# Performance work log

Measured on AMD Instinct MI355X. Metric: run time of the kernel, lower is better.

The kernel has to match this reference:

```python
"""One inference step of a hybrid autoregressive decoder trunk (DEPTH layers), shared weights for a prompt group and a sample group.

Each layer is one adaLN-modulated pre-RMSNorm mixer sub-layer built from parallel head groups.
A single combined input projection feeds two groups:
  A: native sparse attention (NSA) with compressed, selected and sliding branches, QK-norm, NoPE.
  B: multi-scale retention (RetNet), computed chunkwise with rotary.
Each group has its own SiLU gate path. Outputs are concatenated into one output projection, followed by an adaLN-gated residual.

Inputs:
  x_prompt (BATCH, SEQ, D_MODEL), x_sample (DEC_BATCH, DEC_SEQ, D_MODEL)
  c_prompt (BATCH, D_MODEL), c_sample (DEC_BATCH, D_MODEL)
  cache_cmp (DEPTH, N_PHYS, PAGE_SIZE, 2, N_KV, HEAD_DIM): paged raw [k, v] rows of the compressed branch
  cache_slc (DEPTH, N_PHYS, PAGE_SIZE, 2, N_KV, HEAD_DIM): paged [k (k-normed), v] rows of the selection branch
  state_win (DEPTH, DEC_BATCH, min(WINDOW, PAST_LEN), 2, N_KV, HEAD_DIM): last rows of the sliding branch
  state_ret (DEPTH, DEC_BATCH, N_RET_HEADS, DK_RET, DV_RET): retention recurrent state
  page_table (DEC_BATCH, PAST_LEN // PAGE_SIZE) int32; N_PHYS = 1.25 * DEC_BATCH * PAST_LEN // PAGE_SIZE
  weights, each with a leading DEPTH axis

Returns (y_prompt, y_sample, p_cmp, p_slc, p_win, p_ret, s_cmp, s_slc, s_win, s_ret):
  y_prompt (BATCH, SEQ, D_MODEL), y_sample (DEC_BATCH, DEC_SEQ, D_MODEL)
  p_cmp, p_slc (DEPTH, BATCH, SEQ, 2, N_KV, HEAD_DIM): new rows for the paged caches
  p_win (DEPTH, BATCH, min(WINDOW, SEQ), 2, N_KV, HEAD_DIM)
  p_ret (DEPTH, BATCH, N_RET_HEADS, DK_RET, DV_RET)
  s_cmp, s_slc (DEPTH, DEC_BATCH, DEC_SEQ, 2, N_KV, HEAD_DIM)
  s_win (DEPTH, DEC_BATCH, min(WINDOW, min(WINDOW, PAST_LEN) + DEC_SEQ), 2, N_KV, HEAD_DIM)
  s_ret (DEPTH, DEC_BATCH, N_RET_HEADS, DK_RET, DV_RET)
"""
import math
import jax
import jax.numpy as jnp
from jax import lax
import numpy as np

D_MODEL = 1024
BATCH = 4
SEQ = 4096
DEPTH = 1
DEC_BATCH = 32
DEC_SEQ = 1
PAST_LEN = 16384
PAGE_SIZE = 128

D_MIX = D_MODEL
HEAD_DIM = 64
D_NSA = D_MIX // 2
N_HEADS = D_NSA // HEAD_DIM
N_KV = N_HEADS // 4
HPG = N_HEADS // N_KV
CMP_BLOCK = 32
CMP_STRIDE = 16
CMP_HIDDEN = HEAD_DIM
SEL_BLOCK = 64
TOP_N = 16
WINDOW = 512
Q_BLOCK = 128
D_RET = D_MIX - D_NSA
N_RET_HEADS = 4
DV_RET = D_RET // N_RET_HEADS
DK_RET = DV_RET // 2
RET_CHUNK = 128
ROPE_BASE = 10000.0
EPS = 1e-6
NEG = -1e30
FORCE = 1e4
KV_W = N_KV * HEAD_DIM
COLS = (D_NSA, KV_W, KV_W, KV_W, KV_W, KV_W, KV_W, 3 * N_HEADS, D_NSA,
        N_RET_HEADS * DK_RET, N_RET_HEADS * DK_RET, D_RET, D_RET)
D_IN = sum(COLS)
SPLITS = tuple(int(v) for v in np.cumsum(COLS)[:-1])


def rmsnorm(x, g):
    xf = x.astype(jnp.float32)
    y = xf * lax.rsqrt(jnp.mean(xf * xf, axis=-1, keepdims=True) + EPS)
    return (y * g.astype(jnp.float32)).astype(x.dtype)


def masked_softmax(s, mask):
    p = jax.nn.softmax(jnp.where(mask, s, NEG), axis=-1)
    return jnp.where(mask, p, 0.0)


def rotary(x, pos):
    xf = x.astype(jnp.float32)
    half = xf.shape[-1] // 2
    freqs = ROPE_BASE ** (-jnp.arange(half, dtype=jnp.float32) / half)
    ang = pos.astype(jnp.float32)[:, None] * freqs[None, :]
    cos = jnp.cos(ang)[None, :, None, :]
    sin = jnp.sin(ang)[None, :, None, :]
    x1, x2 = xf[..., :half], xf[..., half:]
    return jnp.concatenate([x1 * cos - x2 * sin, x1 * sin + x2 * cos], axis=-1)


def pad_rows(x, mult):
    extra = (-x.shape[1]) % mult
    return jnp.pad(x, ((0, 0), (0, extra)) + ((0, 0),) * (x.ndim - 2))


def gather_pages(cache, page_table):
    rows = cache[page_table]
    return rows.reshape(page_table.shape[0], -1, *cache.shape[2:])


def compress(x, pe, w1, w2):
    b, l = x.shape[:2]
    n_chunk = l // CMP_STRIDE
    span = CMP_BLOCK // CMP_STRIDE
    n_cmp = n_chunk - span + 1
    ch = x.reshape(b, n_chunk, CMP_STRIDE, N_KV, HEAD_DIM)
    blocks = jnp.concatenate([ch[:, o:o + n_cmp] for o in range(span)], axis=2)
    h = jax.nn.silu(jnp.einsum('bnlgd,ldf->bngf', blocks + pe[:, None, :], w1))
    return jnp.einsum('bngf,fd->bngd', h, w2)


def nsa_block(q, q_pos, kc, vc, ks_blk, vs_blk, kw, vw, kw_pos, gates):
    '''q (B,Q,G,HPG,HD); q_pos (Q,); kc/vc (B,NC,G,HD); ks_blk/vs_blk (B,NS,SEL_BLOCK,G,HD);
    kw/vw (B,W,G,HD) with positions kw_pos (W,); gates (B,Q,G,HPG,3). Returns (B,Q,G,HPG,HD) float32.'''
    f32 = jnp.float32
    scale = HEAD_DIM ** -0.5
    q = q.astype(f32)
    b, nq = q.shape[:2]
    n_cmp, n_sel = kc.shape[1], ks_blk.shape[1]
    t = q_pos[:, None]
    c_end = jnp.arange(n_cmp, dtype=jnp.int32) * CMP_STRIDE + CMP_BLOCK - 1
    c_mask = (c_end[None, :] <= t)[None, :, None, None, :]
    s_c = jnp.einsum('bqghd,bngd->bqghn', q, kc.astype(f32)) * scale
    p_c = masked_softmax(s_c, c_mask)
    o_c = jnp.einsum('bqghn,bngd->bqghd', p_c, vc.astype(f32))
    ratio = SEL_BLOCK // CMP_STRIDE
    span = CMP_BLOCK // CMP_STRIDE
    imp = jnp.pad(p_c.sum(axis=3), ((0, 0), (0, 0), (0, 0), (span - 1, ratio * n_sel - n_cmp)))
    imp_t = imp[..., span - 1:span - 1 + ratio * n_sel]
    for n in range(1, span):
        imp_t = imp_t + imp[..., span - 1 - n:span - 1 - n + ratio * n_sel]
    imp_s = imp_t.reshape(b, nq, N_KV, n_sel, ratio).sum(axis=-1)
    blk = jnp.arange(n_sel, dtype=jnp.int32)[None, :]
    jt = (q_pos // SEL_BLOCK)[:, None]
    s_valid = blk * SEL_BLOCK <= t
    forced = (blk == 0) | (blk == jt) | (blk == jt - 1)
    score = jnp.where(s_valid[None, :, None, :], jnp.where(forced[None, :, None, :], FORCE, imp_s), NEG)
    k_eff = min(TOP_N, n_sel)
    _, idx = lax.top_k(score, k_eff)
    b_i = jnp.arange(b)[:, None, None, None]
    g_i = jnp.arange(N_KV)[None, None, :, None]
    ks_sel = ks_blk.transpose(0, 3, 1, 2, 4)[b_i, g_i, idx]
    vs_sel = vs_blk.transpose(0, 3, 1, 2, 4)[b_i, g_i, idx]
    kpos = idx[..., None] * SEL_BLOCK + jnp.arange(SEL_BLOCK, dtype=jnp.int32)
    s_mask = (kpos <= q_pos[None, :, None, None, None]).reshape(b, nq, N_KV, 1, k_eff * SEL_BLOCK)
    s_s = jnp.einsum('bqghd,bqgksd->bqghks', q, ks_sel.astype(f32)) * scale
    s_s = s_s.reshape(b, nq, N_KV, HPG, k_eff * SEL_BLOCK)
    p_s = masked_softmax(s_s, s_mask).reshape(b, nq, N_KV, HPG, k_eff, SEL_BLOCK)
    o_s = jnp.einsum('bqghks,bqgksd->bqghd', p_s, vs_sel.astype(f32))
    kp = kw_pos[None, :]
    w_mask = ((kp <= t) & (kp > t - WINDOW) & (kp >= 0))[None, :, None, None, :]
    s_w = jnp.einsum('bqghd,bwgd->bqghw', q, kw.astype(f32)) * scale
    p_w = masked_softmax(s_w, w_mask)
    o_w = jnp.einsum('bqghw,bwgd->bqghd', p_w, vw.astype(f32))
    g = gates.astype(f32)
    return g[..., 0:1] * o_c + g[..., 1:2] * o_s + g[..., 2:3] * o_w


def retention(q, k, v, s0):
    '''Chunkwise retention, exact per-token causal. q,k (B,L,H,DK), v (B,L,H,DV), s0 (B,H,DK,DV); float32.'''
    b, l = q.shape[:2]
    cl = math.gcd(l, RET_CHUNK)
    n = l // cl
    log_g = jnp.log(1.0 - 2.0 ** (-5.0 - jnp.arange(N_RET_HEADS, dtype=jnp.float32)))
    i = jnp.arange(cl, dtype=jnp.float32)
    diff = i[:, None] - i[None, :]
    d_in = jnp.where(diff >= 0, jnp.exp(log_g[:, None, None] * jnp.maximum(diff, 0.0)), 0.0)
    xi = jnp.exp(log_g[None, :] * (i[:, None] + 1.0))
    zeta = jnp.exp(log_g[None, :] * (cl - 1.0 - i[:, None]))
    g_c = jnp.exp(log_g * cl)

    def chunks(a):
        return a.reshape(b, n, cl, *a.shape[2:]).swapaxes(0, 1)

    def step(s, inp):
        qc, kc, vc = inp
        a = jnp.einsum('bihd,bjhd->bhij', qc, kc) * d_in
        o = jnp.einsum('bhij,bjhe->bihe', a, vc) + jnp.einsum('bihd,bhde->bihe', qc, s) * xi[None, :, :, None]
        s = s * g_c[None, :, None, None] + jnp.einsum('bjhd,bjhe->bhde', kc * zeta[None, :, :, None], vc)
        return s, o

    s, o = lax.scan(step, s0, (chunks(q), chunks(k), chunks(v)))
    return o.swapaxes(0, 1).reshape(b, l, N_RET_HEADS, DV_RET), s


def mix_inputs(x, c, g_norm, w_ada, b_ada, w_in, g_q, g_ks, g_kw):
    b, l = x.shape[:2]
    shift, scale, gate = jnp.split(jax.nn.silu(c) @ w_ada + b_ada, 3, axis=-1)
    h = rmsnorm(x, g_norm) * (1.0 + scale[:, None, :]) + shift[:, None, :]
    q, kc, vc, ks, vs, kw, vw, br, g_a, rq, rk, rv, g_r = jnp.split(h @ w_in, SPLITS, axis=-1)

    def kv(a):
        return a.reshape(b, l, N_KV, HEAD_DIM)

    q = rmsnorm(q.reshape(b, l, N_HEADS, HEAD_DIM), g_q).reshape(b, l, N_KV, HPG, HEAD_DIM)
    br = jax.nn.sigmoid(br).reshape(b, l, N_KV, HPG, 3)
    return (gate, q, kv(kc), kv(vc), rmsnorm(kv(ks), g_ks), kv(vs), rmsnorm(kv(kw), g_kw), kv(vw), br, g_a,
            rq.reshape(b, l, N_RET_HEADS, DK_RET), rk.reshape(b, l, N_RET_HEADS, DK_RET),
            rv.reshape(b, l, N_RET_HEADS, DV_RET), g_r)


def mix_outputs(x, gate, o_nsa, g_a, o_ret, g_r, g_ret, w_out):
    b, l = x.shape[:2]
    y_a = o_nsa.reshape(b, l, D_NSA).astype(x.dtype) * jax.nn.silu(g_a)
    y_r = rmsnorm(o_ret, g_ret).reshape(b, l, D_RET).astype(x.dtype) * jax.nn.silu(g_r)
    return x + gate[:, None, :] * (jnp.concatenate([y_a, y_r], axis=-1) @ w_out)


def prompt_layer(x, c, W):
    (g_norm, w_ada, b_ada, w_in, g_q, g_kc, g_ks, g_kw, pe_ck, w_ck1, w_ck2,
     pe_cv, w_cv1, w_cv2, g_ret, w_out) = W
    b, l = x.shape[:2]
    pos = jnp.arange(l, dtype=jnp.int32)
    (gate, q, kc_raw, vc_raw, ks, vs, kw, vw, br, g_a, rq, rk, rv, g_r) = mix_inputs(
        x, c, g_norm, w_ada, b_ada, w_in, g_q, g_ks, g_kw)
    kc = rmsnorm(compress(kc_raw, pe_ck, w_ck1, w_ck2), g_kc)
    vc = compress(vc_raw, pe_cv, w_cv1, w_cv2)
    ks_blk = ks.reshape(b, l // SEL_BLOCK, SEL_BLOCK, N_KV, HEAD_DIM)
    vs_blk = vs.reshape(b, l // SEL_BLOCK, SEL_BLOCK, N_KV, HEAD_DIM)
    pad_w = ((0, 0), (WINDOW, 0), (0, 0), (0, 0))
    kw_pad = jnp.pad(kw, pad_w)
    vw_pad = jnp.pad(vw, pad_w)
    qb = min(Q_BLOCK, l)

    def q_block(i):
        s0 = i * qb
        return nsa_block(lax.dynamic_slice_in_dim(q, s0, qb, axis=1),
                         s0 + jnp.arange(qb, dtype=jnp.int32), kc, vc, ks_blk, vs_blk,
                         lax.dynamic_slice_in_dim(kw_pad, s0, WINDOW + qb, axis=1),
                         lax.dynamic_slice_in_dim(vw_pad, s0, WINDOW + qb, axis=1),
                         s0 - WINDOW + jnp.arange(WINDOW + qb, dtype=jnp.int32),
                         lax.dynamic_slice_in_dim(br, s0, qb, axis=1))

    o_nsa = lax.map(q_block, jnp.arange(l // qb, dtype=jnp.int32))
    o_nsa = o_nsa.swapaxes(0, 1).reshape(b, l, N_KV, HPG, HEAD_DIM)
    s_init = jnp.zeros((b, N_RET_HEADS, DK_RET, DV_RET), jnp.float32)
    o_ret, s_ret = retention(rotary(rq, pos), rotary(rk, pos) * DK_RET ** -0.5, rv.astype(jnp.float32), s_init)
    y = mix_outputs(x, gate, o_nsa, g_a, o_ret, g_r, g_ret, w_out)
    keep = min(WINDOW, l)
    return y, (jnp.stack([kc_raw, vc_raw], axis=2), jnp.stack([ks, vs], axis=2),
               jnp.stack([kw[:, l - keep:], vw[:, l - keep:]], axis=2), s_ret.astype(x.dtype))


def sample_layer(x, c, cache_cmp, cache_slc, state_win, state_ret, page_table, W):
    (g_norm, w_ada, b_ada, w_in, g_q, g_kc, g_ks, g_kw, pe_ck, w_ck1, w_ck2,
     pe_cv, w_cv1, w_cv2, g_ret, w_out) = W
    b, l = x.shape[:2]
    pos = PAST_LEN + jnp.arange(l, dtype=jnp.int32)
    (gate, q, kc_raw, vc_raw, ks, vs, kw, vw, br, g_a, rq, rk, rv, g_r) = mix_inputs(
        x, c, g_norm, w_ada, b_ada, w_in, g_q, g_ks, g_kw)
    new_cmp = jnp.stack([kc_raw, vc_raw], axis=2)
    new_slc = jnp.stack([ks, vs], axis=2)
    full_cmp = pad_rows(jnp.concatenate(
        [gather_pages(cache_cmp, page_table).astype(x.dtype), new_cmp], axis=1), CMP_STRIDE)
    kc = rmsnorm(compress(full_cmp[:, :, 0], pe_ck, w_ck1, w_ck2), g_kc)
    vc = compress(full_cmp[:, :, 1], pe_cv, w_cv1, w_cv2)
    full_slc = pad_rows(jnp.concatenate(
        [gather_pages(cache_slc, page_table).astype(x.dtype), new_slc], axis=1), SEL_BLOCK)
    slc_blk = full_slc.reshape(b, -1, SEL_BLOCK, 2, N_KV, HEAD_DIM)
    wb = state_win.shape[1]
    win = jnp.concatenate([state_win.astype(x.dtype), jnp.stack([kw, vw], axis=2)], axis=1)
    win_pos = PAST_LEN - wb + jnp.arange(wb + l, dtype=jnp.int32)
    o_nsa = nsa_block(q, pos, kc, vc, slc_blk[:, :, :, 0], slc_blk[:, :, :, 1],
                      win[:, :, 0], win[:, :, 1], win_pos, br)
    o_ret, s_ret = retention(rotary(rq, pos), rotary(rk, pos) * DK_RET ** -0.5,
                             rv.astype(jnp.float32), state_ret.astype(jnp.float32))
    y = mix_outputs(x, gate, o_nsa, g_a, o_ret, g_r, g_ret, w_out)
    keep = min(WINDOW, wb + l)
    return y, (new_cmp, new_slc, win[:, wb + l - keep:], s_ret.astype(x.dtype))


def setup_inputs(seed: int = 0) -> dict:
    key = jax.random.key(seed)
    k = jax.random.split(key, 25)
    n_pages = PAST_LEN // PAGE_SIZE
    n_used = DEC_BATCH * n_pages
    n_phys = n_used + n_used // 4
    win_len = min(WINDOW, PAST_LEN)

    def nrm(kk, shape, s):
        return s * jax.random.normal(kk, shape, jnp.float32)

    def gain(kk, n):
        return 1.0 + nrm(kk, (DEPTH, n), 0.01)

    kv_page = (DEPTH, n_phys, PAGE_SIZE, 2, N_KV, HEAD_DIM)
    page_table = jax.random.permutation(k[8], n_phys)[:n_used].reshape(DEC_BATCH, n_pages).astype(jnp.int32)
    return {
        'x_prompt': nrm(k[0], (BATCH, SEQ, D_MODEL), 1.0),
        'x_sample': nrm(k[1], (DEC_BATCH, DEC_SEQ, D_MODEL), 1.0),
        'c_prompt': nrm(k[2], (BATCH, D_MODEL), 1.0),
        'c_sample': nrm(k[3], (DEC_BATCH, D_MODEL), 1.0),
        'cache_cmp': nrm(k[4], kv_page, 1.0),
        'cache_slc': nrm(k[5], kv_page, 1.0),
        'state_win': nrm(k[6], (DEPTH, DEC_BATCH, win_len, 2, N_KV, HEAD_DIM), 1.0),
        'state_ret': nrm(k[7], (DEPTH, DEC_BATCH, N_RET_HEADS, DK_RET, DV_RET), 0.5),
        'page_table': page_table,
        'g_norm': gain(k[9], D_MODEL),
        'w_ada': nrm(k[10], (DEPTH, D_MODEL, 3 * D_MODEL), 0.5 * D_MODEL ** -0.5),
        'b_ada': nrm(k[11], (DEPTH, 3 * D_MODEL), 0.02),
        'w_in': nrm(k[12], (DEPTH, D_MODEL, D_IN), D_MODEL ** -0.5),
        'g_q': gain(k[13], HEAD_DIM),
        'g_kc': gain(k[14], HEAD_DIM),
        'g_ks': gain(k[15], HEAD_DIM),
        'g_kw': gain(k[16], HEAD_DIM),
        'pe_ck': nrm(k[17], (DEPTH, CMP_BLOCK, HEAD_DIM), 0.1),
        'w_ck1': nrm(k[18], (DEPTH, CMP_BLOCK, HEAD_DIM, CMP_HIDDEN), (CMP_BLOCK * HEAD_DIM) ** -0.5),
        'w_ck2': nrm(k[19], (DEPTH, CMP_HIDDEN, HEAD_DIM), CMP_HIDDEN ** -0.5),
        'pe_cv': nrm(k[20], (DEPTH, CMP_BLOCK, HEAD_DIM), 0.1),
        'w_cv1': nrm(k[21], (DEPTH, CMP_BLOCK, HEAD_DIM, CMP_HIDDEN), (CMP_BLOCK * HEAD_DIM) ** -0.5),
        'w_cv2': nrm(k[22], (DEPTH, CMP_HIDDEN, HEAD_DIM), CMP_HIDDEN ** -0.5),
        'g_ret': gain(k[23], DV_RET),
        'w_out': nrm(k[24], (DEPTH, D_MIX, D_MODEL), D_MIX ** -0.5),
    }


def reference(x_prompt, x_sample, c_prompt, c_sample, cache_cmp, cache_slc, state_win, state_ret, page_table,
              g_norm, w_ada, b_ada, w_in, g_q, g_kc, g_ks, g_kw, pe_ck, w_ck1, w_ck2, pe_cv, w_cv1, w_cv2,
              g_ret, w_out):
    xp, xs = x_prompt, x_sample
    new_p, new_s = [], []
    for li in range(DEPTH):
        W = (g_norm[li], w_ada[li], b_ada[li], w_in[li], g_q[li], g_kc[li], g_ks[li], g_kw[li],
             pe_ck[li], w_ck1[li], w_ck2[li], pe_cv[li], w_cv1[li], w_cv2[li], g_ret[li], w_out[li])
        xp, st_p = prompt_layer(xp, c_prompt, W)
        xs, st_s = sample_layer(xs, c_sample, cache_cmp[li], cache_slc[li], state_win[li], state_ret[li],
                                page_table, W)
        new_p.append(st_p)
        new_s.append(st_s)

    def stack(group, j):
        return jnp.stack([st[j] for st in group])

    return (xp, xs, stack(new_p, 0), stack(new_p, 1), stack(new_p, 2), stack(new_p, 3),
            stack(new_s, 0), stack(new_s, 1), stack(new_s, 2), stack(new_s, 3))
```

## Files before the change

### kernel.hip

```cpp
#include <hip/hip_runtime.h>
#include <stdint.h>
#include <stdio.h>

namespace {
typedef unsigned short bf16_t;
typedef short bf16x8 __attribute__((ext_vector_type(8)));
typedef float f32x4 __attribute__((ext_vector_type(4)));

constexpr int D_MODEL = 1024, BATCH = 4, SEQ = 4096, DEC_BATCH = 32, PAST = 16384;
constexpr int NPAGES = 128, NPHYS = 5120;
constexpr int TP = BATCH * SEQ;
constexpr int R = TP + DEC_BATCH;
constexpr int RPAD = 16640;
constexpr int D_IN = 3352, NPAD = 3584;
constexpr int C_Q = 0, C_KC = 512, C_KS = 768, C_KW = 1024, C_BR = 1280, C_GA = 1304, C_RQ = 1816, C_RK = 2072, C_RV = 2328, C_GR = 2840;
constexpr float EPS = 1e-6f;
constexpr int NT = 512;
constexpr int LDS_BYTES = 147456 + 64;

struct Params {
    const float *x_prompt, *x_sample, *c_prompt, *c_sample, *cache_cmp, *cache_slc, *state_win, *state_ret;
    const int* page_table;
    const float *g_norm, *w_ada, *b_ada, *w_in, *g_q, *g_kc, *g_ks, *g_kw, *pe_ck, *w_ck1, *w_ck2, *pe_cv, *w_cv1, *w_cv2, *g_ret, *w_out;
    float *y, *p_cmp, *p_slc, *p_win, *p_ret, *s_cmp, *s_slc, *s_win, *s_ret;
    unsigned* bar;
    float* mod;
    bf16_t* bt_in;
    bf16_t* bt_out;
    bf16_t* H;
    float* praw;
    bf16_t* qn;
    bf16_t *kcr, *vcr, *ks, *vs, *kw, *vw;
    float* gates;
    bf16_t *ga, *gr;
    bf16_t *rq, *rk;
    bf16_t* rv;
    bf16_t *kc, *vc;
    bf16_t *kcs, *vcs;
    bf16_t* yar;
    float *sloc, *spre;
    float* oret;
    bf16_t* w1p;
    bf16_t* w2t;
    float* b1;
    float *seamA, *seamB;
    float* attb;
    float *ropec, *ropes;
};

__device__ __forceinline__ int tile_src(int pn) { return pn <= 4 ? pn * 256 : pn == 13 ? 1280 : 1304 + (pn - 5) * 256; }
__device__ __forceinline__ bf16_t f2bf(float f) { unsigned u = __float_as_uint(f); u += 0x7fffu + ((u >> 16) & 1u); return (bf16_t)(u >> 16); }
__device__ __forceinline__ float bf2f(bf16_t h) { return __uint_as_float(((unsigned)h) << 16); }
__device__ __forceinline__ float wave_sum(float v) {
#pragma unroll
    for (int o = 1; o < 64; o <<= 1) v += __shfl_xor(v, o);
    return v;
}
__device__ __forceinline__ float wave_max(float v) {
#pragma unroll
    for (int o = 1; o < 64; o <<= 1) v = fmaxf(v, __shfl_xor(v, o));
    return v;
}
__device__ __forceinline__ float silu(float v) { return v / (1.f + __expf(-v)); }
__device__ __forceinline__ float sigmoidf(float v) { return 1.f / (1.f + __expf(-v)); }
__device__ __forceinline__ int opaque_tid() { int t = threadIdx.x; asm volatile("" : "+v"(t)); return t; }
typedef __bf16 bf16x2_t __attribute__((ext_vector_type(2)));
typedef float f32x2_t __attribute__((ext_vector_type(2)));
__device__ __forceinline__ unsigned cvt_pk_bf16(float lo, float hi) { const f32x2_t v = {lo, hi}; return __builtin_bit_cast(unsigned, __builtin_convertvector(v, bf16x2_t)); }
#define WSYNC() asm volatile("s_waitcnt lgkmcnt(0)" ::: "memory")

__device__ __forceinline__ void load8(const bf16_t* p, float (&f)[8]) {
    uint4 u = *(const uint4*)p;
    f[0] = __uint_as_float(u.x << 16); f[1] = __uint_as_float(u.x & 0xffff0000u);
    f[2] = __uint_as_float(u.y << 16); f[3] = __uint_as_float(u.y & 0xffff0000u);
    f[4] = __uint_as_float(u.z << 16); f[5] = __uint_as_float(u.z & 0xffff0000u);
    f[6] = __uint_as_float(u.w << 16); f[7] = __uint_as_float(u.w & 0xffff0000u);
}
__device__ __forceinline__ void load8(const float* p, float (&f)[8]) {
    float4 a = *(const float4*)p, b = *(const float4*)(p + 4);
    f[0] = a.x; f[1] = a.y; f[2] = a.z; f[3] = a.w; f[4] = b.x; f[5] = b.y; f[6] = b.z; f[7] = b.w;
}
__device__ __forceinline__ float load1(const bf16_t* p) { return bf2f(*p); }
__device__ __forceinline__ float load1(const float* p) { return *p; }


#define XB_TMO      128
#define XB_XCNT(j)  (256  + 64 * (j))
#define XB_XSUB(j)  (1280 + 64 * (j))
#define XB_XGEN(j)  (2304 + 64 * (j))
#define XB_TOP      3328
#define XB_TOPGEN   3392
#define XCD_BAR_WORDS 3456
#define XB_SPIN_CAP (1u << 18)
#define LAS __attribute__((address_space(3)))
__device__ __forceinline__ unsigned xb_ld(unsigned* p)              { return __hip_atomic_load(p, __ATOMIC_RELAXED, __HIP_MEMORY_SCOPE_AGENT); }
__device__ __forceinline__ unsigned xb_add(unsigned* p, unsigned v) { return __hip_atomic_fetch_add(p, v, __ATOMIC_RELAXED, __HIP_MEMORY_SCOPE_AGENT); }
__device__ __forceinline__ unsigned xb_xcc_id() { return (unsigned)__builtin_amdgcn_s_getreg((3 << 11) | 20) & 0xFu; }
#define XB_SPIN(cond, bar) do { unsigned _sp = 0; while (cond) { __builtin_amdgcn_s_sleep(1); \
    if ((++_sp & 255u) == 0u) { if (xb_ld(&(bar)[XB_TMO])) break; if (_sp > XB_SPIN_CAP) { atomicAdd(&(bar)[XB_TMO], 1u); break; } } } } while (0)
struct XcdBarrier { unsigned* bar; unsigned x; volatile LAS unsigned* st; };
__device__ __forceinline__ XcdBarrier xcd_barrier_post(unsigned* bar, volatile LAS unsigned* st) {
    XcdBarrier b; b.bar = bar; b.x = xb_xcc_id(); b.st = st;
    if (threadIdx.x == 0) (void)xb_add(&bar[XB_XCNT(b.x)], 1u);
    return b;
}
__device__ __forceinline__ void xcd_barrier_complete(unsigned* bar, unsigned x, unsigned& nloc, unsigned& nx) {
    const unsigned G = gridDim.x * gridDim.y * gridDim.z;
    unsigned sum, cnt, mine, sp = 0u;
    for (;;) {
        sum = 0u; cnt = 0u; mine = 0u;
#pragma unroll
        for (unsigned j = 0; j < 16; ++j) { const unsigned c = xb_ld(&bar[XB_XCNT(j)]); sum += c; cnt += (c > 0u) ? 1u : 0u; mine = (j == x) ? c : mine; }
        if (sum == G) break;
        __builtin_amdgcn_s_sleep(1);
        if ((++sp & 255u) == 0u) { if (xb_ld(&bar[XB_TMO])) break; if (sp > XB_SPIN_CAP) { atomicAdd(&bar[XB_TMO], 1u); break; } }
    }
    nloc = mine > 0u ? mine : 1u; nx = cnt > 0u ? cnt : 1u;
}
__device__ __forceinline__ void xcd_barrier(const XcdBarrier& b) {
    asm volatile("s_waitcnt vmcnt(0)" ::: "memory");
    __syncthreads();
    if (threadIdx.x == 0) {
        unsigned* bar = b.bar;
        __builtin_amdgcn_s_waitcnt(0);
        unsigned nloc = b.st[0], nx = b.st[1];
        if (nloc == 0u) { xcd_barrier_complete(bar, b.x, nloc, nx); b.st[0] = nloc; b.st[1] = nx; }
        const unsigned old = xb_add(&bar[XB_XSUB(b.x)], 1u);
        const unsigned gen = old / nloc;
        if (old + 1u == (gen + 1u) * nloc) {
            __builtin_amdgcn_fence(__ATOMIC_RELEASE, "agent");
            asm volatile("s_waitcnt vmcnt(0)" ::: "memory");
            const unsigned og = xb_add(&bar[XB_TOP], 1u);
            const unsigned tg = og / nx;
            if (og + 1u == (tg + 1u) * nx) xb_add(&bar[XB_TOPGEN], 1u);
            else XB_SPIN(xb_ld(&bar[XB_TOPGEN]) == tg, bar);
            __builtin_amdgcn_fence(__ATOMIC_ACQUIRE, "agent");
            xb_add(&bar[XB_XGEN(b.x)], 1u);
            asm volatile("s_waitcnt vmcnt(0)" ::: "memory");
        } else {
            XB_SPIN(xb_ld(&bar[XB_XGEN(b.x)]) == gen, bar);
            __builtin_amdgcn_fence(__ATOMIC_ACQUIRE, "agent");
            asm volatile("s_waitcnt vmcnt(0)" ::: "memory");
        }
    }
    __syncthreads();
}


__device__ __forceinline__ void wg_signal(unsigned* ctr, bool need_release) {
    asm volatile("s_waitcnt vmcnt(0)" ::: "memory");
    __syncthreads();
    if (threadIdx.x == 0) {
        if (need_release) { __builtin_amdgcn_fence(__ATOMIC_RELEASE, "agent"); asm volatile("s_waitcnt vmcnt(0)" ::: "memory"); }
        (void)__hip_atomic_fetch_add(ctr, 1u, __ATOMIC_RELAXED, __HIP_MEMORY_SCOPE_AGENT);
    }
}
__device__ __forceinline__ void wg_wait(unsigned* ctr, unsigned target, unsigned* tmo) {
    if (threadIdx.x == 0) {
        unsigned sp = 0;
        while (__hip_atomic_load(ctr, __ATOMIC_RELAXED, __HIP_MEMORY_SCOPE_AGENT) < target) {
            __builtin_amdgcn_s_sleep(2);
            if (++sp > (1u << 22)) { atomicAdd(tmo, 1u); break; }
        }
        __builtin_amdgcn_fence(__ATOMIC_ACQUIRE, "agent");
        asm volatile("s_waitcnt vmcnt(0)" ::: "memory");
    }
    __syncthreads();
}
__device__ __forceinline__ void p0_adaln(const Params& p, char* lds, int bid, int nblk) {
    float* sc = (float*)lds;
    float* red = (float*)(lds + 73728);
    const int tid = opaque_tid(), lane = tid & 63, wave = tid >> 6;
    for (int item = bid; item < 96; item += nblk) {
        const int cb = item >> 1, r0 = (item & 1) * 18;
        __syncthreads();
        for (int i = tid; i < 18 * 1024; i += NT) {
            const int row = r0 + (i >> 10), k = i & 1023;
            sc[i] = silu(row < 4 ? p.c_prompt[row * 1024 + k] : p.c_sample[(row - 4) * 1024 + k]);
        }
        __syncthreads();
        const int j = cb * 64 + lane;
        float acc[18];
#pragma unroll
        for (int r = 0; r < 18; ++r) acc[r] = 0.f;
        const int k0 = wave * 128;
#pragma unroll 2
        for (int k = k0; k < k0 + 128; k += 4) {
            const float w0 = p.w_ada[(size_t)k * 3072 + j], w1 = p.w_ada[(size_t)(k + 1) * 3072 + j], w2 = p.w_ada[(size_t)(k + 2) * 3072 + j], w3 = p.w_ada[(size_t)(k + 3) * 3072 + j];
#pragma unroll
            for (int r = 0; r < 18; ++r) { const float4 s = *(const float4*)(sc + r * 1024 + k); acc[r] += s.x * w0 + s.y * w1 + s.z * w2 + s.w * w3; }
        }
#pragma unroll
        for (int r = 0; r < 18; ++r) red[(wave * 18 + r) * 64 + lane] = acc[r];
        __syncthreads();
        for (int i = tid; i < 18 * 64; i += NT) {
            const int r = i >> 6, l = i & 63;
            float s = 0.f;
#pragma unroll
            for (int w = 0; w < 8; ++w) s += red[(w * 18 + r) * 64 + l];
            __hip_atomic_store(&p.mod[(r0 + r) * 3072 + cb * 64 + l], s + p.b_ada[cb * 64 + l], __ATOMIC_RELAXED, __HIP_MEMORY_SCOPE_AGENT);
        }
        wg_signal(p.bar + 3520, false);
    }
}

__device__ __forceinline__ void transpose_item(const float* W, int K, int N, bf16_t* WT, float* scr, int item, int lane, int nblkN) {
    const int kb = item / nblkN, nb = item % nblkN, k0 = kb * 64, n0 = nb * 64;
    float tv[64];
#pragma unroll
    for (int kk = 0; kk < 64; ++kk) tv[kk] = (n0 + lane < N) ? W[(size_t)(k0 + kk) * N + n0 + lane] : 0.f;
#pragma unroll
    for (int kk = 0; kk < 64; ++kk) scr[kk * 65 + lane] = tv[kk];
    WSYNC();
    for (int nn = 0; nn < 64; ++nn) WT[(size_t)(n0 + nn) * K + k0 + lane] = f2bf(scr[lane * 65 + nn]);
    WSYNC();
}
__device__ __forceinline__ void p0_weights(const Params& p, char* lds, int bid, int nblk) {
    const int tid = opaque_tid(), lane = tid & 63, wave = tid >> 6;
    float* scr = (float*)lds + wave * (64 * 65);
    const int gw = bid * 8 + wave, ngw = nblk * 8;
    constexpr int I_IN = 16 * 112, I_OUT = 16 * 16;
    for (int it = gw; it < I_IN + I_OUT; it += ngw) {
        if (it < I_IN) {
            const int kb = it / 112, nb = it % 112, k0 = kb * 64, n0 = nb * 32;
            const int pn = n0 >> 8, pl = n0 & 255, bj = pl >> 7, wc = (pl >> 5) & 3;
            const int cb = tile_src(pn) + wc * 64 + bj * 32;
            const int lim = pn == 13 ? 1304 : D_IN;
            float tv[32];
#pragma unroll
            for (int i = 0; i < 32; ++i) { const int kk = 2 * i + (lane >> 5), c = cb + (lane & 31); tv[i] = c < lim ? p.w_in[(size_t)(k0 + kk) * D_IN + c] : 0.f; }
#pragma unroll
            for (int i = 0; i < 32; ++i) scr[(2 * i + (lane >> 5)) * 33 + (lane & 31)] = tv[i];
            WSYNC();
            const int c8 = lane & 7;
            for (int j = 0; j < 4; ++j) {
                const int n = (lane >> 3) + 8 * j; const float* s = scr + (8 * c8) * 33 + n;
                uint4 o; o.x = cvt_pk_bf16(s[0], s[33]); o.y = cvt_pk_bf16(s[66], s[99]); o.z = cvt_pk_bf16(s[132], s[165]); o.w = cvt_pk_bf16(s[198], s[231]);
                *(uint4*)(p.bt_in + (size_t)(n0 + n) * 1024 + k0 + 8 * c8) = o;
            }
            WSYNC();
        } else transpose_item(p.w_out, 1024, 1024, p.bt_out, scr, it - I_IN, lane, 16);
    }
    const size_t gt = (size_t)bid * NT + tid, ngt = (size_t)nblk * NT;
    for (size_t i = gt; i < (size_t)4097 * 32; i += ngt) {
        const int pi = (int)(i >> 5), fi = (int)i & 31;
        const float ang = (float)(pi < 4096 ? pi : PAST) * powf(10000.f, -(float)fi / 32.f);
        float sn, cs; sincosf(ang, &sn, &cs);
        p.ropec[i] = cs; p.ropes[i] = sn;
    }
    if (bid == (nblk > 200 ? 200 : 0) && wave == 0) {
        const float gq = wave_max(fabsf(p.g_q[lane])), gc = wave_max(fabsf(p.g_kc[lane])), gs = wave_max(fabsf(p.g_ks[lane])), gw = wave_max(fabsf(p.g_kw[lane]));
        if (lane == 0) { const float k = 8.f * 1.03f * 1.44269504088896f * gq; p.attb[0] = k * gc; p.attb[1] = k * gs; p.attb[2] = k * gw; p.attb[3] = 0.f; }
    }
    for (size_t i = gt; i < (size_t)2 * 128 * 1024; i += ngt) {
        const int kv = (int)(i >> 17), n = (int)(i >> 10) & 127, kp = (int)i & 1023;
        const int ks = kp >> 5, G = (kp >> 3) & 3, j = kp & 7;
        const int k = ks * 32 + 16 * (j >> 2) + 4 * G + (j & 3);
        const int l = (k >> 6) + (n >= 64 ? 16 : 0), d = k & 63, f = n & 63;
        p.w1p[i] = f2bf((kv ? p.w_cv1 : p.w_ck1)[(size_t)(l * 64 + d) * 64 + f]);
    }
    for (size_t i = gt; i < (size_t)2 * 64 * 64; i += ngt) {
        const int kv = (int)(i >> 12), d = (int)(i >> 6) & 63, f = (int)i & 63;
        p.w2t[i] = f2bf((kv ? p.w_cv2 : p.w_ck2)[f * 64 + d]);
    }
    for (int o = bid * 8 + wave; o < 128; o += nblk * 8) {
        const int kv = o >> 6, f = o & 63;
        const float* w1 = kv ? p.w_cv1 : p.w_ck1; const float* pe = kv ? p.pe_cv : p.pe_ck;
        float s = 0.f;
        for (int k = lane; k < 2048; k += 64) s += pe[k] * w1[(size_t)k * 64 + f];
        s = wave_sum(s);
        if (lane == 0) p.b1[o] = s;
    }
    for (size_t i = gt; i < (size_t)2 * 8 * 64; i += ngt) {
        const int which = (int)(i >> 9), bg = (int)(i >> 6) & 7, d = (int)i & 63;
        (which ? p.vc : p.kc)[((size_t)bg * 256 + 255) * 64 + d] = 0;
    }
    for (size_t i = gt; i < (size_t)32 * 511 * 64; i += ngt) {
        const int b = (int)(i / (511 * 64)), rem = (int)(i % (511 * 64));
        const float4 v = *(const float4*)(p.state_win + (size_t)b * 512 * 256 + 256 + (size_t)rem * 4);
        *(float4*)(p.s_win + (size_t)b * 512 * 256 + (size_t)rem * 4) = v;
    }
}

__device__ __forceinline__ void p1_norm(const Params& p, char* lds, int bid, int nblk) {
    const int tid = opaque_tid(), lane = tid & 63, wave = tid >> 6;
    volatile int* slot = (volatile int*)(lds + 147456 + 16);
    for (;;) {
        __syncthreads();
        if (tid == 0) *slot = (int)__hip_atomic_fetch_add(p.bar + 3456 + 32, 1u, __ATOMIC_RELAXED, __HIP_MEMORY_SCOPE_AGENT);
        __syncthreads();
        const int chunk = *slot;
        if (chunk * 32 >= R) break;
      float4 xn[4];
      { const int r = chunk * 32 + wave;
        if (r < R) { const float* xr = r < TP ? p.x_prompt + (size_t)r * 1024 : p.x_sample + (size_t)(r - TP) * 1024;
#pragma unroll
          for (int j = 0; j < 4; ++j) xn[j] = *(const float4*)(xr + j * 256 + lane * 4); } }
      for (int r = chunk * 32 + wave; r < R && r < chunk * 32 + 32; r += 8) {
        const int mrow = r < TP ? (r >> 12) : 4 + (r - TP);
        const float* shift = p.mod + mrow * 3072, *scale = shift + 1024;
        float4 v[4], g[4], sc[4], sh[4]; float ss = 0.f;
#pragma unroll
        for (int j = 0; j < 4; ++j) { v[j] = xn[j]; const int c = j * 256 + lane * 4; g[j] = *(const float4*)(p.g_norm + c); sc[j] = *(const float4*)(scale + c); sh[j] = *(const float4*)(shift + c); }
        { const int rn = r + 8;
          if (rn < R && rn < chunk * 32 + 32) { const float* xr = rn < TP ? p.x_prompt + (size_t)rn * 1024 : p.x_sample + (size_t)(rn - TP) * 1024;
#pragma unroll
            for (int j = 0; j < 4; ++j) xn[j] = *(const float4*)(xr + j * 256 + lane * 4); } }
#pragma unroll
        for (int j = 0; j < 4; ++j) ss += v[j].x * v[j].x + v[j].y * v[j].y + v[j].z * v[j].z + v[j].w * v[j].w;
        const float rs = rsqrtf(wave_sum(ss) * (1.f / 1024.f) + EPS);
#pragma unroll
        for (int j = 0; j < 4; ++j) {
            const int c = j * 256 + lane * 4;
            ushort4 o;
            o.x = f2bf(v[j].x * rs * g[j].x * (1.f + sc[j].x) + sh[j].x);
            o.y = f2bf(v[j].y * rs * g[j].y * (1.f + sc[j].y) + sh[j].y);
            o.z = f2bf(v[j].z * rs * g[j].z * (1.f + sc[j].z) + sh[j].z);
            o.w = f2bf(v[j].w * rs * g[j].w * (1.f + sc[j].w) + sh[j].w);
            *(ushort4*)(p.H + (size_t)r * 1024 + c) = o;
        }
      }
    }
}

constexpr int BM = 256, BK = 64, HALF = 128, HT = HALF * BK;
__device__ __forceinline__ int lds_byte(int r, int c) {
    int st = (r >> 4) * 2 + (c >> 5), rr = r & 15, cc = c & 31, ob = rr * 64 + cc * 2;
    return st * 1024 + (ob ^ (((ob >> 9) & 1) << 5));
}
__device__ __forceinline__ void stage_rc(int b, int& Rr, int& Cc) {
    int st = b / 1024, sb = b % 1024, swz = sb ^ (((sb >> 9) & 1) << 5);
    Rr = (st >> 1) * 16 + swz / 64; Cc = (st & 1) * 32 + (swz % 64) / 2;
}

template <class Epi>
__device__ __forceinline__ void gemm_phase(const bf16_t* __restrict__ A, const bf16_t* __restrict__ Bt, int nM, int nN, int K, char* lds, int bid, int nblk, const Epi& epi) {
    bf16_t* shm = (bf16_t*)lds;
#define SA(b, h) (shm + ((b) * 2 + (h)) * HT)
#define SB(b, h) (shm + (4 + (b) * 2 + (h)) * HT)
#define STAGE_X(T, P, BASE, br, kt) do { long _g = (long)(br) * K + (long)(kt) * BK; \
    for (int _i = 0; _i < 2; ++_i) { int _b = (T) * 16 + _i * 8192; int _r, _c; stage_rc(_b, _r, _c); \
      __builtin_amdgcn_global_load_lds((const unsigned*)(BASE + _g + (long)_r * K + _c), \
        (__attribute__((address_space(3))) unsigned*)((char*)(P) + _b), 16, 0, 0); } } while (0)
#define STAGE(P, BASE, br, kt) STAGE_X(tz0, P, BASE, br, kt)
#define LDA(dst, b, h) for (int m = 0; m < 4; ++m) for (int k = 0; k < 2; ++k) \
    dst[m][k] = *reinterpret_cast<const bf16x8*>((char*)SA(b, h) + lds_byte(wr * 64 + m * 16 + fr, k * 32 + fq * 8))
#define LDB(dst, b, h) for (int n = 0; n < 2; ++n) for (int k = 0; k < 2; ++k) \
    dst[n][k] = *reinterpret_cast<const bf16x8*>((char*)SB(b, h) + lds_byte(wc * 32 + n * 16 + fr, k * 32 + fq * 8))
#define MMA(ai, bj, At, Bt_) do { __builtin_amdgcn_s_setprio(1); \
    for (int m = 0; m < 4; ++m) for (int n = 0; n < 2; ++n) for (int k = 0; k < 2; ++k) \
      acc[ai][bj][m][n] = __builtin_amdgcn_mfma_f32_16x16x32_bf16(Bt_[n][k], At[m][k], acc[ai][bj][m][n], 0, 0, 0); \
    __builtin_amdgcn_s_setprio(0); } while (0)
#define WAIT_V(n) asm volatile("s_waitcnt vmcnt(" #n ")" ::: "memory")
#define WAIT_L(n) asm volatile("s_waitcnt lgkmcnt(" #n ")" ::: "memory")
#define BAR __builtin_amdgcn_s_barrier()
#define SCHED __builtin_amdgcn_sched_barrier(0)
    const int nwg = nM * nN;
    for (int tile = bid; tile < nwg; tile += nblk) {
        const int pm = tile / nN, pn = tile % nN;
        const int brow = pm * BM, bcol = pn * BM;
        int tz0 = threadIdx.x; asm volatile("" : "+v"(tz0));
        int wid = tz0 >> 6, lane = tz0 & 63, wr = wid >> 2, wc = wid & 3, fr = lane & 15, fq = lane >> 4;
        f32x4 acc[2][2][4][2] = {};
        bf16x8 At[4][2], B0[2][2], B1[2][2];
        const int nt = K / BK;
        STAGE(SB(0, 0), Bt, bcol, 0); STAGE(SA(0, 0), A, brow, 0);
        STAGE(SB(0, 1), Bt, bcol + HALF, 0); STAGE(SA(0, 1), A, brow + HALF, 0);
        if (wr == 1) BAR;
        WAIT_V(4); BAR;
        STAGE(SB(1, 0), Bt, bcol, 1); STAGE(SA(1, 0), A, brow, 1); STAGE(SB(1, 1), Bt, bcol + HALF, 1);
        WAIT_V(6); BAR;
        for (int t = 0; t < nt - 2; t += 2) {
            LDB(B0, 0, 0); SCHED; LDA(At, 0, 0); STAGE(SA(1, 1), A, brow + HALF, t + 1);
            WAIT_L(8); BAR; WAIT_L(0); MMA(0, 0, At, B0); BAR; SCHED;
            LDB(B1, 0, 1); STAGE(SB(0, 0), Bt, bcol, t + 2);
            BAR; WAIT_L(0); MMA(0, 1, At, B1); BAR;
            LDA(At, 0, 1); STAGE(SA(0, 0), A, brow, t + 2);
            BAR; WAIT_L(0); MMA(1, 0, At, B0); BAR; SCHED;
            STAGE(SB(0, 1), Bt, bcol + HALF, t + 2);
            WAIT_V(6); BAR; MMA(1, 1, At, B1); BAR;
            LDB(B0, 1, 0); SCHED; LDA(At, 1, 0); STAGE(SA(0, 1), A, brow + HALF, t + 2);
            WAIT_L(8); BAR; WAIT_L(0); MMA(0, 0, At, B0); BAR; SCHED;
            LDB(B1, 1, 1); STAGE(SB(1, 0), Bt, bcol, t + 3);
            BAR; WAIT_L(0); MMA(0, 1, At, B1); BAR;
            LDA(At, 1, 1); STAGE(SA(1, 0), A, brow, t + 3);
            BAR; WAIT_L(0); MMA(1, 0, At, B0); BAR; SCHED;
            STAGE(SB(1, 1), Bt, bcol + HALF, t + 3);
            WAIT_V(6); BAR; MMA(1, 1, At, B1); BAR;
        }
        int tz = threadIdx.x; asm volatile("" : "+v"(tz)); wid = tz >> 6; lane = tz & 63; wr = wid >> 2; wc = wid & 3; fr = lane & 15; fq = lane >> 4;
        { LDB(B0, 0, 0); WAIT_V(0); LDA(At, 0, 0); STAGE_X(tz, SA(1, 1), A, brow + HALF, nt - 1);
          BAR; WAIT_L(0); MMA(0, 0, At, B0); BAR;
          LDB(B1, 0, 1); BAR; WAIT_L(0); MMA(0, 1, At, B1); BAR;
          LDA(At, 0, 1); WAIT_V(4); BAR; WAIT_L(0); MMA(1, 0, At, B0); MMA(1, 1, At, B1); BAR; }
        { LDB(B0, 1, 0); LDA(At, 1, 0); WAIT_V(2); BAR; WAIT_L(0); MMA(0, 0, At, B0); BAR;
          LDB(B1, 1, 1); WAIT_V(0); BAR; WAIT_L(0); MMA(0, 1, At, B1); BAR;
          LDA(At, 1, 1); BAR; WAIT_L(0); MMA(1, 0, At, B0); MMA(1, 1, At, B1); BAR; }
        if (wr == 0) BAR;
        epi(acc, brow, bcol, wr, wc, fr, fq);
    }
#undef SA
#undef SB
#undef STAGE_X
#undef STAGE
#undef LDA
#undef LDB
#undef MMA
}

struct EpiOut {
    const Params* p;
    __device__ __forceinline__ void operator()(const f32x4 (&acc)[2][2][4][2], int brow, int bcol, int wr, int wc, int fr, int fq) const {
        const float* gate = p->mod + (brow >> 12) * 3072 + 2048;
        float4 gv[2][2];
#pragma unroll
        for (int bj = 0; bj < 2; ++bj)
#pragma unroll
            for (int nt = 0; nt < 2; ++nt) gv[bj][nt] = *(const float4*)(gate + bcol + bj * HALF + wc * 32 + nt * 16 + 4 * fq);
        float4 xv[2][2][2];
#define EPO_LOAD(buf, rg) do { const float* _x = p->x_prompt + (size_t)(brow + ((rg) >> 2) * HALF + wr * 64 + ((rg) & 3) * 16 + fr) * 1024 + bcol + wc * 32 + 4 * fq; \
        xv[buf][0][0] = *(const float4*)(_x); xv[buf][0][1] = *(const float4*)(_x + 16); xv[buf][1][0] = *(const float4*)(_x + HALF); xv[buf][1][1] = *(const float4*)(_x + HALF + 16); } while (0)
        EPO_LOAD(0, 0);
#pragma unroll
        for (int rg = 0; rg < 8; ++rg) {
            const int ai = rg >> 2, mt = rg & 3, cur = rg & 1;
            if (rg + 1 < 8) EPO_LOAD(cur ^ 1, rg + 1);
            float* yr = p->y + (size_t)(brow + ai * HALF + wr * 64 + mt * 16 + fr) * 1024 + bcol + wc * 32 + 4 * fq;
#pragma unroll
            for (int bj = 0; bj < 2; ++bj)
#pragma unroll
                for (int nt = 0; nt < 2; ++nt) {
                    float4 o; o.x = xv[cur][bj][nt].x + gv[bj][nt].x * acc[ai][bj][mt][nt][0]; o.y = xv[cur][bj][nt].y + gv[bj][nt].y * acc[ai][bj][mt][nt][1];
                    o.z = xv[cur][bj][nt].z + gv[bj][nt].z * acc[ai][bj][mt][nt][2]; o.w = xv[cur][bj][nt].w + gv[bj][nt].w * acc[ai][bj][mt][nt][3];
                    *(float4*)(yr + bj * HALF + nt * 16) = o;
                }
        }
#undef EPO_LOAD
    }
};

struct EpiIn {
    const Params* p;
    __device__ __forceinline__ void operator()(const f32x4 (&acc)[2][2][4][2], int brow, int bcol, int wr, int wc, int fr, int fq) const {
        const int pn = bcol >> 8;
        const Params& P = *p;
        const bool normt = pn <= 1 || ((pn == 3 || pn == 4) && wc < 2);
        float4 g4h[2][2];
        { const float* gn = pn <= 1 ? P.g_q : pn == 3 ? P.g_ks : P.g_kw;
#pragma unroll
          for (int bj = 0; bj < 2; ++bj)
#pragma unroll
            for (int nt = 0; nt < 2; ++nt) g4h[bj][nt] = normt ? *(const float4*)(gn + bj * 32 + nt * 16 + 4 * fq) : make_float4(1.f, 1.f, 1.f, 1.f); }
#pragma unroll
        for (int ai = 0; ai < 2; ++ai)
#pragma unroll
            for (int mt = 0; mt < 4; ++mt) {
                const int r = brow + ai * HALF + wr * 64 + mt * 16 + fr;
                const bool rowok = r < R;
                const bool isp = r < TP;
                const int b = isp ? (r >> 12) : (r - TP), t = isp ? (r & 4095) : 0, pidx = isp ? t : 4096;
                f32x4 v[2][2];
#pragma unroll
                for (int bj = 0; bj < 2; ++bj)
#pragma unroll
                    for (int nt = 0; nt < 2; ++nt) v[bj][nt] = acc[ai][bj][mt][nt];
                if (normt) {
                    float ss = 0.f;
#pragma unroll
                    for (int bj = 0; bj < 2; ++bj)
#pragma unroll
                        for (int nt = 0; nt < 2; ++nt)
#pragma unroll
                            for (int rg = 0; rg < 4; ++rg) ss += v[bj][nt][rg] * v[bj][nt][rg];
                    ss += __shfl_xor(ss, 16); ss += __shfl_xor(ss, 32);
                    const float rs = rsqrtf(ss * (1.f / 64.f) + EPS);
#pragma unroll
                    for (int bj = 0; bj < 2; ++bj)
#pragma unroll
                        for (int nt = 0; nt < 2; ++nt) {
                            const float4 g4 = g4h[bj][nt];
                            v[bj][nt][0] *= rs * g4.x; v[bj][nt][1] *= rs * g4.y; v[bj][nt][2] *= rs * g4.z; v[bj][nt][3] *= rs * g4.w;
                        }
                }
                if (!rowok) continue;
                if (pn == 7 || pn == 8) {
                    const float lgm = __log2f(1.f - exp2f(-5.f - (float)wc)) * (float)((isp ? t : PAST) & 127);
                    const float sc = pn == 7 ? exp2f(lgm) : 0.125f * exp2f(-lgm);
#pragma unroll
                    for (int nt = 0; nt < 2; ++nt) {
                        const float4 c4 = *(const float4*)(P.ropec + (size_t)pidx * 32 + nt * 16 + 4 * fq), s4 = *(const float4*)(P.ropes + (size_t)pidx * 32 + nt * 16 + 4 * fq);
                        const f32x4 x1 = v[0][nt], x2 = v[1][nt];
                        v[0][nt][0] = (x1[0] * c4.x - x2[0] * s4.x) * sc; v[1][nt][0] = (x1[0] * s4.x + x2[0] * c4.x) * sc;
                        v[0][nt][1] = (x1[1] * c4.y - x2[1] * s4.y) * sc; v[1][nt][1] = (x1[1] * s4.y + x2[1] * c4.y) * sc;
                        v[0][nt][2] = (x1[2] * c4.z - x2[2] * s4.z) * sc; v[1][nt][2] = (x1[2] * s4.z + x2[2] * c4.z) * sc;
                        v[0][nt][3] = (x1[3] * c4.w - x2[3] * s4.w) * sc; v[1][nt][3] = (x1[3] * s4.w + x2[3] * c4.w) * sc;
                    }
                }
                if (pn == 5 || pn == 6 || pn == 11 || pn == 12) {
#pragma unroll
                    for (int bj = 0; bj < 2; ++bj)
#pragma unroll
                        for (int nt = 0; nt < 2; ++nt)
#pragma unroll
                            for (int rg = 0; rg < 4; ++rg) v[bj][nt][rg] = silu(v[bj][nt][rg]);
                }
                bf16_t* bdst = nullptr; float* fdst = nullptr;
                if (pn <= 1) bdst = P.qn + (size_t)r * 512 + (pn * 4 + wc) * 64;
                else if (pn == 2) fdst = (isp ? P.p_cmp + (size_t)r * 256 : P.s_cmp + (size_t)b * 256) + wc * 64;
                else if (pn == 3) { fdst = (isp ? P.p_slc + (size_t)r * 256 : P.s_slc + (size_t)b * 256) + wc * 64;
                                    if (isp) bdst = (wc < 2 ? P.ks : P.vs) + ((size_t)(b * 2 + (wc & 1)) * SEQ + t) * 64; }
                else if (pn == 4) { fdst = isp ? (t >= SEQ - 512 ? P.p_win + ((size_t)b * 512 + (t - (SEQ - 512))) * 256 + wc * 64 : nullptr) : P.s_win + ((size_t)b * 512 + 511) * 256 + wc * 64;
                                    if (isp) bdst = (wc < 2 ? P.kw : P.vw) + ((size_t)(b * 2 + (wc & 1)) * SEQ + t) * 64; }
                else if (pn == 5 || pn == 6) bdst = P.ga + (size_t)r * 512 + (pn - 5) * 256 + wc * 64;
                else if (pn == 7) bdst = P.rq + (size_t)r * 256 + wc * 64;
                else if (pn == 8) bdst = P.rk + (size_t)r * 256 + wc * 64;
                else if (pn == 9 || pn == 10) bdst = P.rv + (size_t)r * 512 + (pn - 9) * 256 + wc * 64;
                else if (pn == 11 || pn == 12) bdst = P.gr + (size_t)r * 512 + (pn - 11) * 256 + wc * 64;
                if (pn == 13) {
                    if (wc == 0) {
                        float* gd = P.gates + (size_t)r * 24;
                        { float4 o; o.x = sigmoidf(v[0][0][0]); o.y = sigmoidf(v[0][0][1]); o.z = sigmoidf(v[0][0][2]); o.w = sigmoidf(v[0][0][3]); *(float4*)(gd + 4 * fq) = o; }
                        if (fq < 2) { float4 o; o.x = sigmoidf(v[0][1][0]); o.y = sigmoidf(v[0][1][1]); o.z = sigmoidf(v[0][1][2]); o.w = sigmoidf(v[0][1][3]); *(float4*)(gd + 16 + 4 * fq) = o; }
                    }
                    continue;
                }
#pragma unroll
                for (int bj = 0; bj < 2; ++bj)
#pragma unroll
                    for (int nt = 0; nt < 2; ++nt) {
                        const int cl = bj * 32 + nt * 16 + 4 * fq;
                        if (fdst) { float4 o; o.x = v[bj][nt][0]; o.y = v[bj][nt][1]; o.z = v[bj][nt][2]; o.w = v[bj][nt][3]; *(float4*)(fdst + cl) = o; }
                        if (bdst) { uint2 o; o.x = cvt_pk_bf16(v[bj][nt][0], v[bj][nt][1]); o.y = cvt_pk_bf16(v[bj][nt][2], v[bj][nt][3]); *(uint2*)(bdst + cl) = o; }
                    }
            }
    }
};

__device__ __forceinline__ void p3_rows(const Params& p, int bid, int nblk) {
    const int tid = opaque_tid(), lane = tid & 63, wave = tid >> 6;
    for (int r = bid * 8 + wave; r < R; r += nblk * 8) {
        const float* pr = p.praw + (size_t)r * NPAD;
        const bool isp = r < TP;
        const int b = isp ? (r >> 12) : (r - TP), t = isp ? (r & 4095) : 0;
        const int pos = isp ? t : PAST;
        {
            const float gq = p.g_q[lane];
            for (int hh = 0; hh < 8; ++hh) {
                const float v = pr[C_Q + hh * 64 + lane];
                const float rs = rsqrtf(wave_sum(v * v) * (1.f / 64.f) + EPS);
                p.qn[(size_t)r * 512 + hh * 64 + lane] = f2bf(v * rs * gq);
            }
        }
        float* o_cmp = isp ? p.p_cmp + (size_t)r * 256 : p.s_cmp + (size_t)b * 256;
        float* o_slc = isp ? p.p_slc + (size_t)r * 256 : p.s_slc + (size_t)b * 256;
        float* o_win = isp ? (t >= SEQ - 512 ? p.p_win + ((size_t)b * 512 + (t - (SEQ - 512))) * 256 : nullptr) : p.s_win + ((size_t)b * 512 + 511) * 256;
        for (int j = 0; j < 4; ++j) {
            const int g = j & 1;
            const size_t cidx = ((size_t)(b * 2 + g) * SEQ + t) * 64 + lane;
            {
                const float v = pr[C_KC + j * 64 + lane];
                o_cmp[j * 64 + lane] = v;
                if (isp) { if (j < 2) p.kcr[cidx] = f2bf(v); else p.vcr[cidx] = f2bf(v); }
            }
            {
                float v = pr[C_KS + j * 64 + lane];
                if (j < 2) { const float rs = rsqrtf(wave_sum(v * v) * (1.f / 64.f) + EPS); v = v * rs * p.g_ks[lane]; }
                o_slc[j * 64 + lane] = v;
                if (isp) { if (j < 2) p.ks[cidx] = f2bf(v); else p.vs[cidx] = f2bf(v); }
            }
            {
                float v = pr[C_KW + j * 64 + lane];
                if (j < 2) { const float rs = rsqrtf(wave_sum(v * v) * (1.f / 64.f) + EPS); v = v * rs * p.g_kw[lane]; }
                if (o_win) o_win[j * 64 + lane] = v;
                if (isp) { if (j < 2) p.kw[cidx] = f2bf(v); else p.vw[cidx] = f2bf(v); }
            }
        }
        if (lane < 24) p.gates[(size_t)r * 24 + lane] = sigmoidf(pr[C_BR + lane]);
        for (int i = 0; i < 8; ++i) {
            p.ga[(size_t)r * 512 + i * 64 + lane] = f2bf(silu(pr[C_GA + i * 64 + lane]));
            p.gr[(size_t)r * 512 + i * 64 + lane] = f2bf(silu(pr[C_GR + i * 64 + lane]));
            p.rv[(size_t)r * 512 + i * 64 + lane] = f2bf(pr[C_RV + i * 64 + lane]);
        }
        {
            const int i = lane & 31;
            const float freq = powf(10000.f, -(float)i / 32.f);
            const float ang = (float)pos * freq;
            float sn, cs; sincosf(ang, &sn, &cs);
            for (int hh = 0; hh < 4; ++hh) {
                const float a = pr[C_RQ + hh * 64 + lane], ao = pr[C_RQ + hh * 64 + (lane ^ 32)];
                const float kq = pr[C_RK + hh * 64 + lane], ko = pr[C_RK + hh * 64 + (lane ^ 32)];
                const float oq = lane < 32 ? a * cs - ao * sn : ao * sn + a * cs;
                const float ok = lane < 32 ? kq * cs - ko * sn : ko * sn + kq * cs;
                const float lgm = __log2f(1.f - exp2f(-5.f - (float)hh)) * (float)(pos & 127);
                p.rq[(size_t)r * 256 + hh * 64 + lane] = f2bf(oq * exp2f(lgm));
                p.rk[(size_t)r * 256 + hh * 64 + lane] = f2bf(ok * 0.125f * exp2f(-lgm));
            }
        }
    }
}

typedef unsigned u32x4 __attribute__((ext_vector_type(4)));

struct CmpTile {
    int active;
    int b, c0;
    int seam_idx;
    int is_sample;
};

__device__ __forceinline__ void cmp_second_layer(const Params& p, int kv, const f32x4 (&pre)[4], bf16_t* hb  , const bf16_t* w2s  , bf16_t* dst  , int lane) {
    const int fr = lane & 15, G = lane >> 4;
#pragma unroll
    for (int nt = 0; nt < 4; ++nt)
#pragma unroll
        for (int r = 0; r < 4; ++r) hb[(G * 4 + r) * 64 + nt * 16 + fr] = f2bf(silu(pre[nt][r]));
    WSYNC();
    bf16x8 hf[2];
#pragma unroll
    for (int ks = 0; ks < 2; ++ks) hf[ks] = *(const bf16x8*)(hb + fr * 64 + ks * 32 + G * 8);
    f32x4 out[4];
#pragma unroll
    for (int nt = 0; nt < 4; ++nt) {
        out[nt] = (f32x4){0.f, 0.f, 0.f, 0.f};
#pragma unroll
        for (int ks = 0; ks < 2; ++ks) {
            const bf16x8 wf = *(const bf16x8*)(w2s + (nt * 16 + fr) * 64 + ks * 32 + G * 8);
            out[nt] = __builtin_amdgcn_mfma_f32_16x16x32_bf16(hf[ks], wf, out[nt], 0, 0, 0);
        }
    }
    WSYNC();
    float rs[4] = {1.f, 1.f, 1.f, 1.f};
    if (kv == 0) {
#pragma unroll
        for (int r = 0; r < 4; ++r) {
            float ss = 0.f;
#pragma unroll
            for (int nt = 0; nt < 4; ++nt) ss += out[nt][r] * out[nt][r];
            ss += __shfl_xor(ss, 1); ss += __shfl_xor(ss, 2); ss += __shfl_xor(ss, 4); ss += __shfl_xor(ss, 8);
            rs[r] = rsqrtf(ss * (1.f / 64.f) + EPS);
        }
    }
#pragma unroll
    for (int nt = 0; nt < 4; ++nt) {
        const float gk = kv == 0 ? p.g_kc[nt * 16 + fr] : 1.f;
#pragma unroll
        for (int r = 0; r < 4; ++r) {
            const int row = G * 4 + r;
            if (row < 15) dst[(size_t)row * 64 + nt * 16 + fr] = f2bf(out[nt][r] * rs[r] * gk);
        }
    }
}

__device__ __forceinline__ void compress_setup(const Params& p, char* lds, int kv) {
    const int tid = opaque_tid();
    const float* w1 = kv ? p.w_cv1 : p.w_ck1; const float* pe = kv ? p.pe_cv : p.pe_ck; const float* w2 = kv ? p.w_cv2 : p.w_ck2;
    bf16_t* w2s = (bf16_t*)(lds + 32768); float* b1s = (float*)(lds + 40960); float* part = (float*)(lds + 41216);
    __syncthreads();
    for (int i = tid; i < 4096; i += NT) { const int f = i >> 6, d = i & 63; w2s[d * 64 + f] = f2bf(w2[i]); }
    {
      const int fq4 = tid & 15, ks32 = tid >> 4;
      const float* wp = w1 + (size_t)ks32 * 64 * 64 + 4 * fq4; const float* pp = pe + ks32 * 64;
      float4 s = {0.f, 0.f, 0.f, 0.f};
#pragma unroll 16
      for (int k = 0; k < 64; ++k) { const float4 w = *(const float4*)(wp + (size_t)k * 64); const float pv = pp[k]; s.x += pv * w.x; s.y += pv * w.y; s.z += pv * w.z; s.w += pv * w.w; }
      *(float4*)(part + ks32 * 64 + 4 * fq4) = s; }
    __syncthreads();
    if (tid < 64) { float s = 0.f; for (int j = 0; j < 32; ++j) s += part[j * 64 + tid]; b1s[tid] = s; }
    __syncthreads();
}
template <bool PIN>
__device__ __forceinline__ void compress_pass(const Params& p, char* lds, int kv, const CmpTile& T) {
    const int tid = opaque_tid(), lane = tid & 63, wave = tid >> 6, fr = lane & 15, G = lane >> 4;
    char* ring = lds;
    bf16_t* hb = (bf16_t*)(lds + 16384) + wave * 1024;
    const float* abase[2];
#pragma unroll
    for (int i = 0; i < 2; ++i) {
        const int c = T.c0 + (fr & 7) + 8 * i;
        if (T.is_sample) { const int pg = p.page_table[T.b * NPAGES + (c >> 3)]; abase[i] = p.cache_cmp + (((size_t)pg * 128 + (c & 7) * 16) * 4 + kv * 2) * 64 + (fr >> 3) * 16 + G * 4; }
        else abase[i] = p.p_cmp + (((size_t)T.b * SEQ + (size_t)c * 16) * 4 + kv * 2) * 64 + (fr >> 3) * 16 + G * 4;
    }
    const bool lowl = fr < 8;
    const bf16_t* w2s = (const bf16_t*)(lds + 32768); const float* b1s = (const float*)(lds + 40960);
    const int wq_ = tid & 15, wkk = tid >> 4;
    const float* wsrc = (kv ? p.w_cv1 : p.w_ck1) + (size_t)wkk * 64 + 4 * wq_;
    const int wdst = (4 * wq_) * 64 + ((((wkk >> 2) & 3) ^ (wq_ & 3)) * 16) + (((wkk >> 4) * 4 + (wkk & 3)) * 2);
    f32x4 acc[2][8];
#pragma unroll
    for (int g = 0; g < 2; ++g)
#pragma unroll
        for (int nt = 0; nt < 8; ++nt) acc[g][nt] = (f32x4){0.f, 0.f, 0.f, 0.f};
    f32x4 wq[4][2]; f32x4 aq[4][2][2];
#define CMP_LOADW(u, s) do { const float* _w = wsrc + (((s) >> 1) * 64 + ((s) & 1) * 32) * 64; wq[u][0] = *(const f32x4*)(_w); wq[u][1] = *(const f32x4*)(_w + 65536); } while (0)
#define CMP_STOREW(slot, u) do { bf16_t* _r = (bf16_t*)(ring + (slot) * 8192 + wdst); \
        const unsigned _a = cvt_pk_bf16(wq[u][0][0], wq[u][0][1]), _b = cvt_pk_bf16(wq[u][0][2], wq[u][0][3]), _c = cvt_pk_bf16(wq[u][1][0], wq[u][1][1]), _d = cvt_pk_bf16(wq[u][1][2], wq[u][1][3]); \
        _r[0] = (bf16_t)_a; _r[32] = (bf16_t)(_a >> 16); _r[64] = (bf16_t)_b; _r[96] = (bf16_t)(_b >> 16); \
        _r[2048] = (bf16_t)_c; _r[2080] = (bf16_t)(_c >> 16); _r[2112] = (bf16_t)_d; _r[2144] = (bf16_t)(_d >> 16); } while (0)
#define CMP_LOADA(u, s) do { if (T.active) { const int _o = ((s) >> 1) * 256 + ((s) & 1) * 32; \
        aq[u][0][0] = __builtin_nontemporal_load((const f32x4*)(abase[0] + _o)); aq[u][0][1] = __builtin_nontemporal_load((const f32x4*)(abase[1] + _o)); \
        aq[u][1][0] = __builtin_nontemporal_load((const f32x4*)(abase[0] + _o + 64)); aq[u][1][1] = __builtin_nontemporal_load((const f32x4*)(abase[1] + _o + 64)); } } while (0)
#pragma unroll
    for (int u = 0; u < 4; ++u) { CMP_LOADW(u, u); CMP_LOADA(u, u); }
    CMP_STOREW(0, 0);
    __syncthreads();
#pragma unroll
    for (int s0 = 0; s0 < 32; s0 += 4) {
#pragma unroll
        for (int u = 0; u < 4; ++u) {
            const int s = s0 + u;
            CMP_STOREW((s + 1) & 1, (u + 1) & 3);
            bf16x8 af[2];
            if (T.active) {
#pragma unroll
                for (int g = 0; g < 2; ++g) {
                    u32x4 t;
                    f32x4 x0, x1;
#pragma unroll
                    for (int e = 0; e < 4; ++e) {
                        const float give = lowl ? aq[u][g][1][e] : aq[u][g][0][e];
                        const float recv = __builtin_bit_cast(float, __builtin_amdgcn_mov_dpp(__builtin_bit_cast(int, give), 0x128, 0xF, 0xF, true));
                        x0[e] = lowl ? aq[u][g][0][e] : recv; x1[e] = lowl ? recv : aq[u][g][1][e];
                    }
                    t[0] = cvt_pk_bf16(x0[0], x0[1]); t[1] = cvt_pk_bf16(x0[2], x0[3]);
                    t[2] = cvt_pk_bf16(x1[0], x1[1]); t[3] = cvt_pk_bf16(x1[2], x1[3]);
                    af[g] = __builtin_bit_cast(bf16x8, t);
                }
            }
            if (PIN) __builtin_amdgcn_sched_barrier(0);
            { const int sl = s + 4 < 32 ? s + 4 : 31; CMP_LOADW(u, sl); CMP_LOADA(u, sl); }
            if (PIN) __builtin_amdgcn_sched_barrier(0);
            if (T.active) {
                const char* slab = ring + (s & 1) * 8192;
#pragma unroll
                for (int nt = 0; nt < 8; ++nt) {
                    const int n = nt * 16 + fr;
                    const bf16x8 bfrag = *(const bf16x8*)(slab + n * 64 + ((G ^ ((n >> 2) & 3)) * 16));
                    acc[0][nt] = __builtin_amdgcn_mfma_f32_16x16x32_bf16(af[0], bfrag, acc[0][nt], 0, 0, 0);
                    acc[1][nt] = __builtin_amdgcn_mfma_f32_16x16x32_bf16(af[1], bfrag, acc[1][nt], 0, 0, 0);
                }
            }
            __syncthreads();
        }
    }
#undef CMP_LOADW
#undef CMP_STOREW
#undef CMP_LOADA
    if (!T.active) return;
#pragma unroll
    for (int g = 0; g < 2; ++g) {
        f32x4 pre[4];
#pragma unroll
        for (int nt = 0; nt < 4; ++nt) {
            const float bias = b1s[nt * 16 + fr];
            const float nb0 = __shfl_down(acc[g][4 + nt][0], 16);
            pre[nt][0] = acc[g][nt][0] + acc[g][4 + nt][1] + bias;
            pre[nt][1] = acc[g][nt][1] + acc[g][4 + nt][2] + bias;
            pre[nt][2] = acc[g][nt][2] + acc[g][4 + nt][3] + bias;
            pre[nt][3] = acc[g][nt][3] + nb0 + bias;
            if (T.seam_idx >= 0) {
                if (G == 3) p.seamA[((size_t)T.seam_idx * 2 + g) * 64 + nt * 16 + fr] = acc[g][nt][3];
                if (G == 0) p.seamB[((size_t)T.seam_idx * 2 + g) * 64 + nt * 16 + fr] = acc[g][4 + nt][0];
            }
        }
        bf16_t* dst = T.is_sample ? (kv ? p.vcs : p.kcs) + ((size_t)(T.b * 2 + g) * 1024 + T.c0) * 64
                                  : (kv ? p.vc : p.kc) + ((size_t)(T.b * 2 + g) * 256 + T.c0) * 64;
        cmp_second_layer(p, kv, pre, hb, w2s, dst, lane);
    }
}

__device__ __forceinline__ void compress_sample(const Params& p, char* lds, int bid, int nblk) {
    const int wave = opaque_tid() >> 6;
    int kv_set = -1;
    for (int pass = bid; pass < 512; pass += nblk) {
        const int P = pass & 7, kv = (pass >> 3) & 1, b = pass >> 4;
        CmpTile T; T.active = 1; T.b = b; T.c0 = P * 128 + wave * 16; T.is_sample = 1;
        T.seam_idx = (b * 2 + kv) * 64 + (T.c0 >> 4);
        if (kv != kv_set) { compress_setup(p, lds, kv); kv_set = kv; }
        __syncthreads();
        compress_pass<false>(p, lds, kv, T);
    }
}

__device__ __forceinline__ void compress_prompt_ksplit_item(const Params& p, char* lds, int item) {
    const int tid = opaque_tid(), lane = tid & 63, wave = tid >> 6, fr = lane & 15, G = lane >> 4;
    f32x4* part = (f32x4*)lds;
    {
        const int kv = item / 68, tile = item % 68, b = tile / 17, c0 = (tile % 17) * 15;
        const float* abase = p.p_cmp + (((size_t)b * SEQ + (size_t)(c0 + fr) * 16) * 4 + kv * 2) * 64 + G * 4;
        const bf16_t* wbase = p.w1p + ((size_t)kv * 128 + fr) * 1024 + G * 8;
        f32x4 acc[2][8];
#pragma unroll
        for (int g = 0; g < 2; ++g)
#pragma unroll
            for (int nt = 0; nt < 8; ++nt) acc[g][nt] = (f32x4){0.f, 0.f, 0.f, 0.f};
#pragma unroll
        for (int u = 0; u < 4; ++u) {
            const int s = wave * 4 + u;
            const float* a = abase + (s >> 1) * 256 + (s & 1) * 32;
            bf16x8 af[2];
#pragma unroll
            for (int g = 0; g < 2; ++g) {
                const f32x4 x0 = *(const f32x4*)(a + g * 64), x1 = *(const f32x4*)(a + g * 64 + 16);
                u32x4 t; t[0] = cvt_pk_bf16(x0[0], x0[1]); t[1] = cvt_pk_bf16(x0[2], x0[3]); t[2] = cvt_pk_bf16(x1[0], x1[1]); t[3] = cvt_pk_bf16(x1[2], x1[3]);
                af[g] = __builtin_bit_cast(bf16x8, t);
            }
#pragma unroll
            for (int nt = 0; nt < 8; ++nt) {
                const bf16x8 wf = *(const bf16x8*)(wbase + (size_t)nt * 16 * 1024 + s * 32);
                acc[0][nt] = __builtin_amdgcn_mfma_f32_16x16x32_bf16(af[0], wf, acc[0][nt], 0, 0, 0);
                acc[1][nt] = __builtin_amdgcn_mfma_f32_16x16x32_bf16(af[1], wf, acc[1][nt], 0, 0, 0);
            }
        }
        __syncthreads();
#pragma unroll
        for (int g = 0; g < 2; ++g)
#pragma unroll
            for (int nt = 0; nt < 8; ++nt) part[((wave * 2 + g) * 8 + nt) * 64 + lane] = acc[g][nt];
        __syncthreads();
        if (wave < 2) {
            const int g = wave;
            f32x4 tot[8];
#pragma unroll
            for (int nt = 0; nt < 8; ++nt) {
                tot[nt] = part[((0 * 2 + g) * 8 + nt) * 64 + lane];
#pragma unroll
                for (int w = 1; w < 8; ++w) tot[nt] += part[((w * 2 + g) * 8 + nt) * 64 + lane];
            }
            f32x4 pre[4];
#pragma unroll
            for (int nt = 0; nt < 4; ++nt) {
                const float bias = p.b1[kv * 64 + nt * 16 + fr];
                const float nb0 = __shfl_down(tot[4 + nt][0], 16);
                pre[nt][0] = tot[nt][0] + tot[4 + nt][1] + bias; pre[nt][1] = tot[nt][1] + tot[4 + nt][2] + bias;
                pre[nt][2] = tot[nt][2] + tot[4 + nt][3] + bias; pre[nt][3] = tot[nt][3] + nb0 + bias;
            }
            bf16_t* hb = (bf16_t*)(lds + 131072) + wave * 1024;
            bf16_t* dst = (kv ? p.vc : p.kc) + ((size_t)(b * 2 + g) * 256 + c0) * 64;
            cmp_second_layer(p, kv, pre, hb, p.w2t + (size_t)kv * 4096, dst, lane);
        }
        __syncthreads();
    }
}
__device__ __forceinline__ void compress_seams(const Params& p, int bid, int nblk) {
    const int tid = opaque_tid(), lane = tid & 63, wave = tid >> 6;
    if (bid < 0) return;
    for (int it = bid * 8 + wave; it < 32 * 2 * 2 * 63; it += nblk * 8) {
        const int Tt = it % 63, rest = it / 63, g = rest & 1, kv = (rest >> 1) & 1, b = rest >> 2;
        const size_t sa = ((size_t)((b * 2 + kv) * 64 + Tt) * 2 + g) * 64 + lane, sb = ((size_t)((b * 2 + kv) * 64 + Tt + 1) * 2 + g) * 64 + lane;
        const float h = silu(p.seamA[sa] + p.seamB[sb] + p.b1[kv * 64 + lane]);
        const float* w2 = kv ? p.w_cv2 : p.w_ck2;
        float o = 0.f;
        for (int f = 0; f < 64; ++f) o += bf2f(f2bf(__shfl(h, f))) * bf2f(f2bf(w2[f * 64 + lane]));
        if (kv == 0) { const float rs = rsqrtf(wave_sum(o * o) * (1.f / 64.f) + EPS); o = o * rs * p.g_kc[lane]; }
        ((kv ? p.vcs : p.kcs) + ((size_t)(b * 2 + g) * 1024 + 16 * Tt + 15) * 64)[lane] = f2bf(o);
    }
}
__device__ __forceinline__ void compress_prompt(const Params& p, char* lds, int bid, int nblk) {
    const int wave = opaque_tid() >> 6;
    for (int pass = bid; pass < 18; pass += nblk) {
        const int kv = pass / 9, pp = pass % 9, tile = pp * 8 + wave;
        CmpTile T; T.active = tile < 68; T.b = T.active ? tile / 17 : 0; T.c0 = T.active ? (tile % 17) * 15 : 0; T.is_sample = 0; T.seam_idx = -1;
        compress_setup(p, lds, kv);
        __syncthreads();
        compress_pass<false>(p, lds, kv, T);
    }
}

template <typename T>
__device__ __forceinline__ void attend64(const float* qs, float* pl, const T* kbase, const T* vbase, size_t stride, bool valid, int lane, float (&m)[4], float (&l)[4], float (&o)[4]) {
    float s[4] = {0.f, 0.f, 0.f, 0.f};
    if (valid) {
        const T* kr = kbase + (size_t)lane * stride;
        float kfa[8][8];
#pragma unroll
        for (int c = 0; c < 8; ++c) load8(kr + c * 8, kfa[c]);
#pragma unroll
        for (int c = 0; c < 8; ++c)
#pragma unroll
            for (int h = 0; h < 4; ++h)
#pragma unroll
                for (int j = 0; j < 8; ++j) s[h] += qs[h * 64 + c * 8 + j] * kfa[c][j];
    }
    const unsigned long long vm = __ballot(valid);
    if (vm == 0ull) return;
#pragma unroll
    for (int h = 0; h < 4; ++h) {
        const float sv = valid ? s[h] * 0.125f : -1e30f;
        const float mn = fmaxf(m[h], wave_max(sv));
        const float alpha = __expf(m[h] - mn);
        const float pv = valid ? __expf(sv - mn) : 0.f;
        l[h] = l[h] * alpha + wave_sum(pv); o[h] *= alpha; m[h] = mn;
        pl[h * 64 + lane] = pv;
    }
    WSYNC();
    const int kfirst = __ffsll((long long)vm) - 1;
#pragma unroll 16
    for (int kk = 0; kk < 64; ++kk) {
        const int kr = ((vm >> kk) & 1ull) ? kk : kfirst;
        const float vv = load1(vbase + (size_t)kr * stride + lane);
#pragma unroll
        for (int h = 0; h < 4; ++h) o[h] += pl[h * 64 + kk] * vv;
    }
    WSYNC();
}

__device__ __forceinline__ void cmp_branch(const float* qs, float* pl, float* ps, const bf16_t* kc, const bf16_t* vc, int n_c, int lane, float (&oc)[4]) {
    float m[4] = {-1e30f, -1e30f, -1e30f, -1e30f}, l[4] = {0.f, 0.f, 0.f, 0.f};
    for (int c0 = 0; c0 < n_c; c0 += 64) {
        const bool valid = c0 + lane < n_c;
        float s[4] = {0.f, 0.f, 0.f, 0.f};
        if (valid) {
            const bf16_t* kr = kc + (size_t)(c0 + lane) * 64;
#pragma unroll 2
            for (int c = 0; c < 8; ++c) {
                float kf[8]; load8(kr + c * 8, kf);
#pragma unroll
                for (int h = 0; h < 4; ++h)
#pragma unroll
                    for (int j = 0; j < 8; ++j) s[h] += qs[h * 64 + c * 8 + j] * kf[j];
            }
        }
#pragma unroll
        for (int h = 0; h < 4; ++h) {
            const float sv = valid ? s[h] * 0.125f : -1e30f;
            const float mn = fmaxf(m[h], wave_max(sv));
            const float pv = valid ? __expf(sv - mn) : 0.f;
            l[h] = l[h] * __expf(m[h] - mn) + wave_sum(pv); m[h] = mn;
        }
    }
    for (int c0 = 0; c0 < n_c; c0 += 64) {
        const bool valid = c0 + lane < n_c;
        float s[4] = {0.f, 0.f, 0.f, 0.f};
        if (valid) {
            const bf16_t* kr = kc + (size_t)(c0 + lane) * 64;
#pragma unroll 2
            for (int c = 0; c < 8; ++c) {
                float kf[8]; load8(kr + c * 8, kf);
#pragma unroll
                for (int h = 0; h < 4; ++h)
#pragma unroll
                    for (int j = 0; j < 8; ++j) s[h] += qs[h * 64 + c * 8 + j] * kf[j];
            }
        }
        float psum = 0.f;
#pragma unroll
        for (int h = 0; h < 4; ++h) {
            const float pv = valid ? __expf(s[h] * 0.125f - m[h]) / l[h] : 0.f;
            pl[h * 64 + lane] = pv; psum += pv;
        }
        if (valid) ps[1 + c0 + lane] = psum;
        WSYNC();
        const int nk = min(64, n_c - c0);
        for (int kk = 0; kk < nk; ++kk) {
            const float vv = bf2f(vc[(size_t)(c0 + kk) * 64 + lane]);
#pragma unroll
            for (int h = 0; h < 4; ++h) oc[h] += pl[h * 64 + kk] * vv;
        }
        WSYNC();
    }
}

__device__ __forceinline__ void topk16(float* sc, int* sel, int n_sel, int lane) {
    for (int round = 0; round < 16; ++round) {
        float bv = -3.0e38f; int bi = 0x7fffffff;
        for (int j = lane; j < n_sel; j += 64) { const float v = sc[j]; if (v > bv) { bv = v; bi = j; } }
#pragma unroll
        for (int o = 1; o < 64; o <<= 1) {
            const float ov = __shfl_xor(bv, o); const int oi = __shfl_xor(bi, o);
            if (ov > bv || (ov == bv && oi < bi)) { bv = ov; bi = oi; }
        }
        if (lane == 0) { sel[round] = bi; sc[bi] = -3.4e38f; }
        WSYNC();
    }
}

constexpr int ATT_WLDS = 256 + 256 + 1040 + 272 + 16;
__device__ __forceinline__ void p5_attention(const Params& p, char* lds, int bid, int nblk) {
    const int tid = threadIdx.x, lane = tid & 63, wave = tid >> 6;
    float* wl = (float*)lds + wave * ATT_WLDS;
    float *qs = wl, *pl = wl + 256, *ps = wl + 512, *sc = wl + 1552; int* sel = (int*)(wl + 1824);
    const int gw = bid * 8 + wave, ngw = nblk * 8;
    for (int it = gw; it < R * 2; it += ngw) {
        const int r = it >> 1, g = it & 1;
        const bool isp = r < TP;
        const int b = isp ? (r >> 12) : (r - TP), t = isp ? (r & 4095) : PAST;
        const int n_sel = isp ? 64 : 257;
        const int n_cmax = isp ? 255 : 1023;
#pragma unroll
        for (int h = 0; h < 4; ++h) qs[h * 64 + lane] = bf2f(p.qn[(size_t)r * 512 + (g * 4 + h) * 64 + lane]);
        for (int i = lane; i < 4 * n_sel + 1; i += 64) ps[i] = 0.f;
        WSYNC();
        int n_c = t >= 31 ? (t - 31) / 16 + 1 : 0; if (n_c > n_cmax) n_c = n_cmax;
        float oc[4] = {0.f, 0.f, 0.f, 0.f};
        {
            const bf16_t* kc = isp ? p.kc + (size_t)(b * 2 + g) * 256 * 64 : p.kcs + (size_t)(b * 2 + g) * 1024 * 64;
            const bf16_t* vc = isp ? p.vc + (size_t)(b * 2 + g) * 256 * 64 : p.vcs + (size_t)(b * 2 + g) * 1024 * 64;
            cmp_branch(qs, pl, ps, kc, vc, n_c, lane, oc);
        }
        const int jt = t >> 6;
        for (int j = lane; j < n_sel; j += 64) {
            float imp = 0.f;
#pragma unroll
            for (int rr = 0; rr < 4; ++rr) imp += ps[4 * j + rr + 1] + ps[4 * j + rr];
            const bool valid = j * 64 <= t, forced = (j == 0) || (j == jt) || (j == jt - 1);
            sc[j] = valid ? (forced ? 1e4f : imp) : -1e30f;
        }
        WSYNC();
        topk16(sc, sel, n_sel, lane);
        float ms[4] = {-1e30f, -1e30f, -1e30f, -1e30f}, lsum[4] = {0.f, 0.f, 0.f, 0.f}, os[4] = {0.f, 0.f, 0.f, 0.f};
        for (int k = 0; k < 16; ++k) {
            const int j = sel[k];
            if (j * 64 > t) continue;
            const bool valid = j * 64 + lane <= t;
            if (isp) {
                const size_t base = ((size_t)(b * 2 + g) * SEQ + (size_t)j * 64) * 64;
                attend64<bf16_t>(qs, pl, p.ks + base, p.vs + base, 64, valid, lane, ms, lsum, os);
            } else if (j == 256) {
                attend64<float>(qs, pl, p.s_slc + (size_t)b * 256 + g * 64, p.s_slc + (size_t)b * 256 + 128 + g * 64, 256, valid, lane, ms, lsum, os);
            } else {
                const int pg = p.page_table[b * NPAGES + (j >> 1)];
                const float* base = p.cache_slc + (((size_t)pg * 128 + (j & 1) * 64) * 4 + g) * 64;
                attend64<float>(qs, pl, base, base + 128, 256, valid, lane, ms, lsum, os);
            }
        }
        float mw[4] = {-1e30f, -1e30f, -1e30f, -1e30f}, lw[4] = {0.f, 0.f, 0.f, 0.f}, ow[4] = {0.f, 0.f, 0.f, 0.f};
        if (isp) {
            const int start = t - 511 > 0 ? t - 511 : 0;
            for (int c0 = start; c0 <= t; c0 += 64) {
                const size_t base = ((size_t)(b * 2 + g) * SEQ + c0) * 64;
                attend64<bf16_t>(qs, pl, p.kw + base, p.vw + base, 64, c0 + lane <= t, lane, mw, lw, ow);
            }
        } else {
            for (int c0 = 0; c0 < 512; c0 += 64) {
                const float* base = p.s_win + ((size_t)b * 512 + c0) * 256 + g * 64;
                attend64<float>(qs, pl, base, base + 128, 256, true, lane, mw, lw, ow);
            }
        }
#pragma unroll
        for (int h = 0; h < 4; ++h) {
            const float* gt = p.gates + (size_t)r * 24 + g * 12 + h * 3;
            const float o = gt[0] * oc[h] + gt[1] * (os[h] / lsum[h]) + gt[2] * (ow[h] / lw[h]);
            const int col = (g * 4 + h) * 64 + lane;
            p.yar[(size_t)r * 1024 + col] = f2bf(o * bf2f(p.ga[(size_t)r * 512 + col]));
        }
    }
}


typedef short s16x4 __attribute__((ext_vector_type(4)));
#define ATT_NEG (-__builtin_inff())
constexpr int ATT_KC = 0, ATT_VC = 32768, ATT_KB = 65536, ATT_VB = 98304, ATT_SC = 131072;
constexpr float ATT_CS = 0.125f * 1.44269504088896f;

__device__ __forceinline__ void att_stage(LAS char* dst, const bf16_t* rows, int tid) {
    const int key = tid >> 3, slot = tid & 7;
    __builtin_amdgcn_global_load_lds((const unsigned*)(rows + key * 64 + ((slot ^ (key & 7)) * 8)), (LAS unsigned*)(dst + tid * 16), 16, 0, 0);
}
__device__ __forceinline__ void att_qk(const LAS char* Kb, const bf16x8 (&qf)[2], const int (&koff)[2], f32x4 (&st)[4]) {
#pragma unroll
    for (int tk = 0; tk < 4; ++tk) {
        st[tk] = (f32x4){0.f, 0.f, 0.f, 0.f};
#pragma unroll
        for (int ks = 0; ks < 2; ++ks) {
            const bf16x8 kf = *(const LAS bf16x8*)(Kb + tk * 2048 + koff[ks]);
            st[tk] = __builtin_amdgcn_mfma_f32_16x16x32_bf16(kf, qf[ks], st[tk], 0, 0, 0);
        }
    }
}
template <int O0, int O1>
__device__ __forceinline__ void att_tr8(unsigned a0, unsigned a1, unsigned a2, unsigned a3, s16x4 (&v)[8]) {
    asm volatile(
        "ds_read_b64_tr_b16 %0, %8 offset:%12\n\t"
        "ds_read_b64_tr_b16 %1, %8 offset:%13\n\t"
        "ds_read_b64_tr_b16 %2, %9 offset:%12\n\t"
        "ds_read_b64_tr_b16 %3, %9 offset:%13\n\t"
        "ds_read_b64_tr_b16 %4, %10 offset:%12\n\t"
        "ds_read_b64_tr_b16 %5, %10 offset:%13\n\t"
        "ds_read_b64_tr_b16 %6, %11 offset:%12\n\t"
        "ds_read_b64_tr_b16 %7, %11 offset:%13\n\t"
        "s_waitcnt lgkmcnt(0)"
        : "=&v"(v[0]), "=&v"(v[1]), "=&v"(v[2]), "=&v"(v[3]), "=&v"(v[4]), "=&v"(v[5]), "=&v"(v[6]), "=&v"(v[7])
        : "v"(a0), "v"(a1), "v"(a2), "v"(a3), "i"(O0), "i"(O1) : "memory");
}
__device__ __forceinline__ void att_pv(const LAS char* Vb, const f32x4 (&pt)[4], const int (&voff)[4], f32x4 (&o)[4]) {
    const unsigned vb = (unsigned)(unsigned long long)Vb;
    const unsigned a0 = vb + voff[0], a1 = vb + voff[1], a2 = vb + voff[2], a3 = vb + voff[3];
#pragma unroll
    for (int kst = 0; kst < 2; ++kst) {
        u32x4 pk;
        pk[0] = cvt_pk_bf16(pt[2 * kst][0], pt[2 * kst][1]); pk[1] = cvt_pk_bf16(pt[2 * kst][2], pt[2 * kst][3]);
        pk[2] = cvt_pk_bf16(pt[2 * kst + 1][0], pt[2 * kst + 1][1]); pk[3] = cvt_pk_bf16(pt[2 * kst + 1][2], pt[2 * kst + 1][3]);
        const bf16x8 pf = __builtin_bit_cast(bf16x8, pk);
        s16x4 v[8];
        if (kst == 0) att_tr8<0, 2048>(a0, a1, a2, a3, v); else att_tr8<4096, 6144>(a0, a1, a2, a3, v);
#pragma unroll
        for (int dt = 0; dt < 4; ++dt) {
            const s16x4 x0 = v[2 * dt], x1 = v[2 * dt + 1];
            bf16x8 vf; vf[0] = x0[0]; vf[1] = x0[1]; vf[2] = x0[2]; vf[3] = x0[3]; vf[4] = x1[0]; vf[5] = x1[1]; vf[6] = x1[2]; vf[7] = x1[3];
            o[dt] = __builtin_amdgcn_mfma_f32_16x16x32_bf16(vf, pf, o[dt], 0, 0, 0);
        }
    }
}
__device__ __forceinline__ void att_exp(f32x4 (&st)[4], float nb, float& l) {
    typedef float f32x2 __attribute__((ext_vector_type(2)));
    const f32x2 cs2 = {ATT_CS, ATT_CS}, nb2 = {nb, nb};
    f32x2 ls2 = {0.f, 0.f};
#pragma unroll
    for (int tk = 0; tk < 4; ++tk)
#pragma unroll
        for (int r = 0; r < 4; r += 2) {
            const f32x2 s2 = {st[tk][r], st[tk][r + 1]};
            const f32x2 e2 = __builtin_elementwise_fma(s2, cs2, nb2);
            f32x2 p2; p2.x = __builtin_amdgcn_exp2f(e2.x); p2.y = __builtin_amdgcn_exp2f(e2.y);
            st[tk][r] = p2.x; st[tk][r + 1] = p2.y; ls2 += p2;
        }
    l += ls2.x + ls2.y;
}
__device__ __forceinline__ void att_prompt_unit(const Params& p, char* lds, int b, int g, int qt) {
    LAS char* l3 = (LAS char*)lds;
    const int tid = opaque_tid(), lane = tid & 63, wave = tid >> 6, fr = lane & 15, G = lane >> 4;
    const int qi = fr >> 2, h = fr & 3;
    const int t0 = qt * 32, tq0 = t0 + 4 * wave, t_row = tq0 + qi, jt = t0 >> 6;
    const size_t r = (size_t)b * SEQ + t_row;
    const size_t kvbase = (size_t)(b * 2 + g) * SEQ * 64;
    const float shc = p.attb[0], shs = p.attb[1], shw = p.attb[2];
    int koff[2], voff[4];
#pragma unroll
    for (int ks = 0; ks < 2; ++ks) koff[ks] = fr * 128 + (((ks * 4 + G) ^ (fr & 7)) * 16);
    { const int kq = 4 * G + (fr >> 2);
#pragma unroll
      for (int dt = 0; dt < 4; ++dt) voff[dt] = kq * 128 + (((dt * 2 + ((fr & 3) >> 1)) ^ (kq & 7)) * 16) + (fr & 1) * 8; }
    asm volatile("s_waitcnt lgkmcnt(0)" ::: "memory"); __builtin_amdgcn_s_barrier(); asm volatile("" ::: "memory");
    {
        const bf16_t* kc = p.kc + (size_t)(b * 2 + g) * 256 * 64; const bf16_t* vc = p.vc + (size_t)(b * 2 + g) * 256 * 64;
#pragma unroll
        for (int c = 0; c < 4; ++c) { att_stage(l3 + ATT_KC + c * 8192, kc + c * 4096, tid); att_stage(l3 + ATT_VC + c * 8192, vc + c * 4096, tid); }
    }
    bf16x8 qf[2];
#pragma unroll
    for (int ks = 0; ks < 2; ++ks) qf[ks] = *(const bf16x8*)(p.qn + r * 512 + (g * 4 + h) * 64 + ks * 32 + G * 8);
    const int c_lo = (t0 - 511 > 0 ? t0 - 511 : 0) >> 6;
    const int n_s = jt + 1, n_tot = n_s + (jt - c_lo + 1);
#define ATT_STAGE_CHUNK(idx) do { const int _i = (idx); const bool _w = _i >= n_s; const int _cj = _w ? c_lo + (_i - n_s) : _i; \
        att_stage(l3 + ATT_KB + (_i & 3) * 8192, (_w ? p.kw : p.ks) + kvbase + (size_t)_cj * 4096, tid); \
        att_stage(l3 + ATT_VB + (_i & 3) * 8192, (_w ? p.vw : p.vs) + kvbase + (size_t)_cj * 4096, tid); } while (0)
    ATT_STAGE_CHUNK(0); ATT_STAGE_CHUNK(1);
    if (n_tot > 2) { ATT_STAGE_CHUNK(2); asm volatile("s_waitcnt vmcnt(6)" ::: "memory"); }
    else asm volatile("s_waitcnt vmcnt(4)" ::: "memory");
    asm volatile("s_waitcnt lgkmcnt(0)" ::: "memory"); __builtin_amdgcn_s_barrier(); asm volatile("" ::: "memory");
    f32x4 oc[4];
#pragma unroll
    for (int dt = 0; dt < 4; ++dt) oc[dt] = (f32x4){0.f, 0.f, 0.f, 0.f};
    unsigned long long mymask;
    unsigned long long unionmask;
    {
        f32x4 sr[4][4];
#pragma unroll
        for (int c = 0; c < 4; ++c) att_qk(l3 + ATT_KC + c * 8192, qf, koff, sr[c]);
        const int ncrow = t_row >= 31 ? (t_row - 31) / 16 + 1 : 0;
        float lsum = 0.f;
#pragma unroll
        for (int c = 0; c < 4; ++c)
#pragma unroll
            for (int tk = 0; tk < 4; ++tk)
#pragma unroll
                for (int rg = 0; rg < 4; ++rg) {
                    const int i = c * 64 + tk * 16 + G * 4 + rg;
                    const float pv = i < ncrow ? __builtin_amdgcn_exp2f(sr[c][tk][rg] * ATT_CS - shc) : 0.f;
                    sr[c][tk][rg] = pv; lsum += pv;
                }
        lsum += __shfl_xor(lsum, 16); lsum += __shfl_xor(lsum, 32);
        const float inv = lsum > 0.f ? 1.f / lsum : 0.f;
        float* sc = (float*)(lds + ATT_SC) + wave * 512;
        float* bs = sc + 256;
        float av[4][4];
#pragma unroll
        for (int c = 0; c < 4; ++c)
#pragma unroll
            for (int tk = 0; tk < 4; ++tk) {
#pragma unroll
                for (int rg = 0; rg < 4; ++rg) sr[c][tk][rg] *= inv;
                float a = 2.f * (sr[c][tk][0] + sr[c][tk][1] + sr[c][tk][2]) + sr[c][tk][3], b3 = sr[c][tk][3];
                a += __builtin_bit_cast(float, __builtin_amdgcn_mov_dpp(__builtin_bit_cast(int, a), 0xB1, 0xF, 0xF, true));
                a += __builtin_bit_cast(float, __builtin_amdgcn_mov_dpp(__builtin_bit_cast(int, a), 0x4E, 0xF, 0xF, true));
                b3 += __builtin_bit_cast(float, __builtin_amdgcn_mov_dpp(__builtin_bit_cast(int, b3), 0xB1, 0xF, 0xF, true));
                b3 += __builtin_bit_cast(float, __builtin_amdgcn_mov_dpp(__builtin_bit_cast(int, b3), 0x4E, 0xF, 0xF, true));
                av[c][tk] = a;
                if (h == 0) bs[qi * 64 + (c * 4 + tk) * 4 + G] = b3;
            }
        WSYNC();
#pragma unroll
        for (int c = 0; c < 4; ++c)
#pragma unroll
            for (int tk = 0; tk < 4; ++tk) {
                const int j = (c * 4 + tk) * 4 + G;
                const float pr = j > 0 ? bs[qi * 64 + j - 1] : 0.f;
                const bool valid = j * 64 <= t_row, forced = (j == 0) || (j == jt) || (j == jt - 1);
                if (h == 0) sc[qi * 64 + j] = valid ? (forced ? 1e4f : av[c][tk] + pr) : -1e30f;
            }
#pragma unroll
        for (int c = 0; c < 4; ++c) att_pv(l3 + ATT_VC + c * 8192, sr[c], voff, oc);
        WSYNC();
        unsigned long long mq[4];
        {
            float sj[4]; int rank[4] = {0, 0, 0, 0};
#pragma unroll
            for (int q = 0; q < 4; ++q) sj[q] = sc[q * 64 + lane];
#pragma unroll 2
            for (int jp = 0; jp <= jt; ++jp) {
                const bool lower = jp < lane;
#pragma unroll
                for (int q = 0; q < 4; ++q) {
                    const float v = __builtin_bit_cast(float, __builtin_amdgcn_readlane(__builtin_bit_cast(int, sj[q]), jp));
                    rank[q] += (v > sj[q] || (v == sj[q] && lower)) ? 1 : 0;
                }
            }
#pragma unroll
            for (int q = 0; q < 4; ++q) mq[q] = __ballot(rank[q] < 16 && lane * 64 <= tq0 + q);
        }
        unionmask = mq[0] | mq[1] | mq[2] | mq[3];
        mymask = qi == 0 ? mq[0] : qi == 1 ? mq[1] : qi == 2 ? mq[2] : mq[3];
        WSYNC();
    }
    f32x4 os[4], ow[4];
#pragma unroll
    for (int dt = 0; dt < 4; ++dt) { os[dt] = (f32x4){0.f, 0.f, 0.f, 0.f}; ow[dt] = (f32x4){0.f, 0.f, 0.f, 0.f}; }
    float ls = 0.f, lw = 0.f;
    for (int it = 0; it < n_tot; ++it) {
        if (it + 2 < n_tot) asm volatile("s_waitcnt vmcnt(4)" ::: "memory");
        else if (it + 1 < n_tot) asm volatile("s_waitcnt vmcnt(2)" ::: "memory");
        else asm volatile("s_waitcnt vmcnt(0)" ::: "memory");
        asm volatile("s_waitcnt lgkmcnt(0)" ::: "memory"); __builtin_amdgcn_s_barrier(); asm volatile("" ::: "memory");
        if (it + 3 < n_tot) ATT_STAGE_CHUNK(it + 3);
        const LAS char* Kb = l3 + ATT_KB + (it & 3) * 8192; const LAS char* Vb = l3 + ATT_VB + (it & 3) * 8192;
        if (it < n_s) {
            const int j = it;
            if ((unionmask >> j) & 1ull) {
                f32x4 st[4];
                att_qk(Kb, qf, koff, st);
                const float nb = ((mymask >> j) & 1ull) ? -shs : ATT_NEG;
                if (j == jt) {
                    asm volatile("" ::: "memory");
#pragma unroll
                    for (int tk = 0; tk < 4; ++tk)
#pragma unroll
                        for (int rg = 0; rg < 4; ++rg) { const int pos = j * 64 + tk * 16 + G * 4 + rg; if (pos > t_row) st[tk][rg] = ATT_NEG; }
                }
                att_exp(st, nb, ls);
                att_pv(Vb, st, voff, os);
            }
        } else {
            const int cj = c_lo + (it - n_s);
            f32x4 st[4];
            att_qk(Kb, qf, koff, st);
            if (cj * 64 + 63 > tq0 || cj * 64 <= tq0 + 3 - 512) {
                asm volatile("" ::: "memory");
#pragma unroll
                for (int tk = 0; tk < 4; ++tk)
#pragma unroll
                    for (int rg = 0; rg < 4; ++rg) { const int pos = cj * 64 + tk * 16 + G * 4 + rg; if (!(pos <= t_row && pos > t_row - 512)) st[tk][rg] = ATT_NEG; }
            }
            att_exp(st, -shw, lw);
            att_pv(Vb, st, voff, ow);
        }
    }
#undef ATT_STAGE_CHUNK
    ls += __shfl_xor(ls, 16); ls += __shfl_xor(ls, 32);
    lw += __shfl_xor(lw, 16); lw += __shfl_xor(lw, 32);
    const float* gt = p.gates + r * 24 + g * 12 + h * 3;
    const float g0 = gt[0], g1 = gt[1] / ls, g2 = gt[2] / lw;
    const int colb = (g * 4 + h) * 64;
    uint2 gavv[4];
#pragma unroll
    for (int dt = 0; dt < 4; ++dt) gavv[dt] = *(const uint2*)(p.ga + r * 512 + colb + dt * 16 + G * 4);
#pragma unroll
    for (int dt = 0; dt < 4; ++dt) {
        const int d = dt * 16 + G * 4;
        const uint2 gav = gavv[dt];
        float v[4];
#pragma unroll
        for (int rg = 0; rg < 4; ++rg) v[rg] = g0 * oc[dt][rg] + g1 * os[dt][rg] + g2 * ow[dt][rg];
        v[0] *= __uint_as_float(gav.x << 16); v[1] *= __uint_as_float(gav.x & 0xffff0000u);
        v[2] *= __uint_as_float(gav.y << 16); v[3] *= __uint_as_float(gav.y & 0xffff0000u);
        uint2 o; o.x = cvt_pk_bf16(v[0], v[1]); o.y = cvt_pk_bf16(v[2], v[3]);
        *(uint2*)(p.yar + r * 1024 + colb + d) = o;
    }
}

__device__ __forceinline__ void dot4(const float* qs, const bf16_t* kr, float (&s)[4]) {
    uint4 raw[8];
#pragma unroll
    for (int c = 0; c < 8; ++c) raw[c] = *(const uint4*)(kr + c * 8);
#pragma unroll
    for (int c = 0; c < 8; ++c) {
        float kf[8];
        kf[0] = __uint_as_float(raw[c].x << 16); kf[1] = __uint_as_float(raw[c].x & 0xffff0000u); kf[2] = __uint_as_float(raw[c].y << 16); kf[3] = __uint_as_float(raw[c].y & 0xffff0000u);
        kf[4] = __uint_as_float(raw[c].z << 16); kf[5] = __uint_as_float(raw[c].z & 0xffff0000u); kf[6] = __uint_as_float(raw[c].w << 16); kf[7] = __uint_as_float(raw[c].w & 0xffff0000u);
#pragma unroll
        for (int hh = 0; hh < 4; ++hh)
#pragma unroll
            for (int j = 0; j < 8; ++j) s[hh] += qs[hh * 64 + c * 8 + j] * kf[j];
    }
}
__device__ __forceinline__ void att_sample_unit(const Params& p, char* lds, int b, int g) {
    const int tid = opaque_tid(), lane = tid & 63, wave = tid >> 6;
    float* L = (float*)lds;
    float* qs = L;
    float* ps = L + 256;
    float* sc = L + 1296;
    int* sel = (int*)(L + 1568);
    float* red = L + 1600;
    float* part = L + 1664;
    float* pl = L + 1664 + 8 * 3 * 4 * 66 + wave * 256;
    const size_t r = TP + b;
    __syncthreads();
    if (tid < 256) qs[tid] = bf2f(p.qn[r * 512 + g * 256 + tid]);
    for (int i = tid; i < 1040; i += NT) ps[i] = 0.f;
    __syncthreads();
    const bf16_t* kc = p.kcs + (size_t)(b * 2 + g) * 1024 * 64; const bf16_t* vc = p.vcs + (size_t)(b * 2 + g) * 1024 * 64;
    const int n_c = 1023;
    float m1[4] = {-1e30f, -1e30f, -1e30f, -1e30f}, l1[4] = {0.f, 0.f, 0.f, 0.f};
    for (int cc = 0; cc < 2; ++cc) {
        const int i = wave * 128 + cc * 64 + lane; const bool valid = i < n_c;
        float s[4] = {0.f, 0.f, 0.f, 0.f};
        if (valid) dot4(qs, kc + (size_t)i * 64, s);
#pragma unroll
        for (int hh = 0; hh < 4; ++hh) {
            const float sv = valid ? s[hh] * 0.125f : -1e30f;
            const float mn = fmaxf(m1[hh], wave_max(sv));
            l1[hh] = l1[hh] * __expf(m1[hh] - mn) + wave_sum(valid ? __expf(sv - mn) : 0.f); m1[hh] = mn;
        }
    }
    if (lane == 0) {
#pragma unroll
        for (int hh = 0; hh < 4; ++hh) { red[wave * 8 + hh] = m1[hh]; red[wave * 8 + 4 + hh] = l1[hh]; }
    }
    __syncthreads();
    float M[4], Ls[4];
#pragma unroll
    for (int hh = 0; hh < 4; ++hh) {
        float mm = -1e30f;
        for (int w = 0; w < 8; ++w) mm = fmaxf(mm, red[w * 8 + hh]);
        float ll = 0.f;
        for (int w = 0; w < 8; ++w) ll += red[w * 8 + 4 + hh] * __expf(red[w * 8 + hh] - mm);
        M[hh] = mm; Ls[hh] = ll;
    }
    float oc[4] = {0.f, 0.f, 0.f, 0.f};
    for (int cc = 0; cc < 2; ++cc) {
        const int i0 = wave * 128 + cc * 64, i = i0 + lane; const bool valid = i < n_c;
        float s[4] = {0.f, 0.f, 0.f, 0.f};
        if (valid) dot4(qs, kc + (size_t)i * 64, s);
        float psum = 0.f;
#pragma unroll
        for (int hh = 0; hh < 4; ++hh) { const float pv = valid ? __expf(s[hh] * 0.125f - M[hh]) / Ls[hh] : 0.f; pl[hh * 64 + lane] = pv; psum += pv; }
        if (valid) ps[1 + i] = psum;
        WSYNC();
        const int nk = min(64, n_c - i0);
#pragma unroll 16
        for (int kk = 0; kk < 64; ++kk) {
            const float vv = bf2f(vc[(size_t)(i0 + (kk < nk ? kk : 0)) * 64 + lane]);
#pragma unroll
            for (int hh = 0; hh < 4; ++hh) oc[hh] += pl[hh * 64 + kk] * vv;
        }
        WSYNC();
    }
    __syncthreads();
    if (wave == 0) {
        const int t = PAST, jt = t >> 6;
        for (int j = lane; j < 257; j += 64) {
            float imp = 0.f;
#pragma unroll
            for (int rr = 0; rr < 4; ++rr) imp += ps[4 * j + rr + 1] + ps[4 * j + rr];
            const bool valid = j * 64 <= t, forced = (j == 0) || (j == jt) || (j == jt - 1);
            sc[j] = valid ? (forced ? 1e4f : imp) : -1e30f;
        }
        WSYNC();
        topk16(sc, sel, 257, lane);
    }
    __syncthreads();
    float msv[4] = {-1e30f, -1e30f, -1e30f, -1e30f}, lsv[4] = {0.f, 0.f, 0.f, 0.f}, osv[4] = {0.f, 0.f, 0.f, 0.f};
    for (int k = 2 * wave; k < 2 * wave + 2; ++k) {
        const int j = sel[k];
        if (j * 64 > PAST) continue;
        const bool valid = j * 64 + lane <= PAST;
        if (j == 256) attend64<float>(qs, pl, p.s_slc + (size_t)b * 256 + g * 64, p.s_slc + (size_t)b * 256 + 128 + g * 64, 256, valid, lane, msv, lsv, osv);
        else {
            const int pg = p.page_table[b * NPAGES + (j >> 1)];
            const float* base = p.cache_slc + (((size_t)pg * 128 + (j & 1) * 64) * 4 + g) * 64;
            attend64<float>(qs, pl, base, base + 128, 256, valid, lane, msv, lsv, osv);
        }
    }
    float mwv[4] = {-1e30f, -1e30f, -1e30f, -1e30f}, lwv[4] = {0.f, 0.f, 0.f, 0.f}, owv[4] = {0.f, 0.f, 0.f, 0.f};
    {
        const float* base = p.s_win + ((size_t)b * 512 + wave * 64) * 256 + g * 64;
        attend64<float>(qs, pl, base, base + 128, 256, true, lane, mwv, lwv, owv);
    }
#pragma unroll
    for (int hh = 0; hh < 4; ++hh) {
        float* pc = part + ((wave * 3 + 0) * 4 + hh) * 66; pc[lane] = oc[hh];
        float* pS = part + ((wave * 3 + 1) * 4 + hh) * 66; pS[lane] = osv[hh]; if (lane == 0) { pS[64] = msv[hh]; pS[65] = lsv[hh]; }
        float* pw = part + ((wave * 3 + 2) * 4 + hh) * 66; pw[lane] = owv[hh]; if (lane == 0) { pw[64] = mwv[hh]; pw[65] = lwv[hh]; }
    }
    __syncthreads();
    if (tid < 256) {
        const int hh = tid >> 6, d = tid & 63;
        float c = 0.f;
        for (int w = 0; w < 8; ++w) c += part[((w * 3 + 0) * 4 + hh) * 66 + d];
        float res[2];
#pragma unroll
        for (int br = 1; br < 3; ++br) {
            float mm = -1e30f;
            for (int w = 0; w < 8; ++w) mm = fmaxf(mm, part[((w * 3 + br) * 4 + hh) * 66 + 64]);
            float num = 0.f, den = 0.f;
            for (int w = 0; w < 8; ++w) { const float* q = part + ((w * 3 + br) * 4 + hh) * 66; const float e = __expf(q[64] - mm); num += q[d] * e; den += q[65] * e; }
            res[br - 1] = num / den;
        }
        const float* gt = p.gates + r * 24 + g * 12 + hh * 3;
        const int col = (g * 4 + hh) * 64 + d;
        p.yar[r * 1024 + col] = f2bf((gt[0] * c + gt[1] * res[0] + gt[2] * res[1]) * bf2f(p.ga[r * 512 + col]));
    }
    __syncthreads();
}

__device__ __forceinline__ void ret_out_item(const Params& p, char* lds, int it);
__device__ __forceinline__ void att_phase(const Params& p, char* lds, int bid, int nblk) {
    const int x = bid & 7;
    unsigned* ctr = p.bar + 3584 + 64 * x;
    volatile int* slot = (volatile int*)(lds + 147456 + 16);
    const int tid = opaque_tid();
    for (;;) {
        __syncthreads();
        if (tid == 0) *slot = (int)__hip_atomic_fetch_add(ctr, 1u, __ATOMIC_RELAXED, __HIP_MEMORY_SCOPE_AGENT);
        __syncthreads();
        const int w = *slot;
        if (w >= 136) break;
        if (w < 8) att_sample_unit(p, lds, 4 * x + (w >> 1), w & 1);
        else att_prompt_unit(p, lds, x >> 1, x & 1, 127 - (w - 8));
    }
}
__device__ __forceinline__ void ret_out_queue(const Params& p, char* lds, int bid, int nblk) {
    const int x = bid & 7;
    unsigned* ctr = p.bar + 3584 + 64 * x + 16;
    volatile int* slot = (volatile int*)(lds + 147456 + 16);
    const int tid = opaque_tid();
    wg_wait(p.bar + 3456, (unsigned)nblk, p.bar + XB_TMO);
    for (;;) {
        __syncthreads();
        if (tid == 0) *slot = (int)__hip_atomic_fetch_add(ctr, 1u, __ATOMIC_RELAXED, __HIP_MEMORY_SCOPE_AGENT);
        __syncthreads();
        const int w = *slot;
        if (w >= 80) break;
        ret_out_item(p, lds, x + 8 * w);
    }
}

__device__ __forceinline__ float ret_gamma(int h) { return 1.f - exp2f(-5.f - (float)h); }

__device__ __forceinline__ void p6a_local(const Params& p, int bid, int nblk) {
    const int tid = opaque_tid();
    const int e = tid & 127, dg = tid >> 7;
    for (int it = bid; it < 4 * 4 * 32; it += nblk) {
        const int n = it & 31, h = (it >> 5) & 3, b = it >> 7;
        const float lg = __logf(ret_gamma(h));
        float acc[16];
#pragma unroll
        for (int i = 0; i < 16; ++i) acc[i] = 0.f;
        for (int j = 0; j < 128; ++j) {
            const size_t r = (size_t)b * SEQ + n * 128 + j;
            const float z = __expf(lg * (float)(127 - j));
            const float v = bf2f(p.rv[r * 512 + h * 128 + e]) * z;
            const bf16_t* kr = p.rk + r * 256 + h * 64 + dg * 16;
#pragma unroll
            for (int i = 0; i < 16; ++i) acc[i] += bf2f(kr[i]) * v;
        }
        float* out = p.sloc + ((size_t)it * 64 + dg * 16) * 128 + e;
#pragma unroll
        for (int i = 0; i < 16; ++i) out[i * 128] = acc[i];
    }
}
__device__ __forceinline__ void p6b_scan(const Params& p, int bid, int nblk) {
    const size_t gt = (size_t)bid * NT + threadIdx.x, ngt = (size_t)nblk * NT;
    for (size_t i = gt; i < (size_t)16 * 8192; i += ngt) {
        const int bh = (int)(i >> 13), el = (int)(i & 8191), h = bh & 3;
        const float gc = __expf(__logf(ret_gamma(h)) * 128.f);
        float S = 0.f, lv[32];
#pragma unroll
        for (int n = 0; n < 32; ++n) lv[n] = p.sloc[((size_t)bh * 32 + n) * 8192 + el];
#pragma unroll
        for (int n = 0; n < 32; ++n) {
            p.spre[((size_t)bh * 32 + n) * 8192 + el] = S;
            S = S * gc + lv[n];
        }
        p.p_ret[(size_t)bh * 8192 + el] = S;
    }
    for (size_t i = gt; i < (size_t)128 * 8192; i += ngt) {
        const int bh = (int)(i >> 13), el = (int)(i & 8191), h = bh & 3, b = bh >> 2, d = el >> 7, e = el & 127;
        const size_t r = TP + b;
        const float k = bf2f(p.rk[r * 256 + h * 64 + d]), v = bf2f(p.rv[r * 512 + h * 128 + e]);
        p.s_ret[i] = p.state_ret[i] * ret_gamma(h) + k * v;
    }
}
__device__ __forceinline__ void p6c_out(const Params& p, char* lds, int bid, int nblk) {
    float* Am = (float*)lds;
    const int tid = opaque_tid();
    for (int it = bid; it < 4 * 4 * 32 + 128; it += nblk) {
        if (it < 512) {
            const int n = it & 31, h = (it >> 5) & 3, b = it >> 7;
            const float lg = __logf(ret_gamma(h));
            const size_t r0 = (size_t)b * SEQ + n * 128;
            for (int idx = tid; idx < 128 * 128; idx += NT) {
                const int i = idx >> 7, j = idx & 127;
                float a = 0.f;
                if (j <= i) {
                    const bf16_t* qr = p.rq + (r0 + i) * 256 + h * 64; const bf16_t* kr = p.rk + (r0 + j) * 256 + h * 64;
#pragma unroll
                    for (int c = 0; c < 8; ++c) { float qf[8], kf[8]; load8(qr + c * 8, qf); load8(kr + c * 8, kf);
#pragma unroll
                        for (int u = 0; u < 8; ++u) a += qf[u] * kf[u]; }
                    a *= __expf(lg * (float)(i - j));
                }
                Am[i * 129 + j] = a;
            }
            __syncthreads();
            const int e = tid & 127, ig = tid >> 7;
            const float* S = p.spre + (size_t)it * 8192;
            for (int i = ig * 32; i < ig * 32 + 32; ++i) {
                float o = 0.f;
                for (int j = 0; j <= i; ++j) o += Am[i * 129 + j] * bf2f(p.rv[(r0 + j) * 512 + h * 128 + e]);
                float qs = 0.f;
                const bf16_t* qr = p.rq + (r0 + i) * 256 + h * 64;
                for (int d = 0; d < 64; ++d) qs += bf2f(qr[d]) * S[d * 128 + e];
                o += qs * __expf(lg * (float)(i + 1));
                p.oret[(r0 + i) * 512 + h * 128 + e] = o;
            }
            __syncthreads();
        } else {
            const int bh = it - 512, h = bh & 3, b = bh >> 2;
            const size_t r = TP + b;
            if (tid < 128) {
                const int e = tid;
                const bf16_t* qr = p.rq + r * 256 + h * 64; const bf16_t* kr = p.rk + r * 256 + h * 64;
                const float* S0 = p.state_ret + (size_t)bh * 8192;
                float qs = 0.f, qk = 0.f;
                for (int d = 0; d < 64; ++d) { const float q = bf2f(qr[d]); qs += q * S0[d * 128 + e]; qk += q * bf2f(kr[d]); }
                p.oret[r * 512 + h * 128 + e] = qs * ret_gamma(h) + qk * bf2f(p.rv[r * 512 + h * 128 + e]);
            }
        }
    }
}
__device__ __forceinline__ void p6d_norm(const Params& p, int bid, int nblk) {
    const int tid = opaque_tid(), lane = tid & 63, wave = tid >> 6;
    for (int it = bid * 8 + wave; it < R * 4; it += nblk * 8) {
        const int r = it >> 2, h = it & 3;
        const float* o = p.oret + (size_t)r * 512 + h * 128;
        const float v0 = o[lane], v1 = o[lane + 64];
        const float rs = rsqrtf(wave_sum(v0 * v0 + v1 * v1) * (1.f / 128.f) + EPS);
        p.yar[(size_t)r * 1024 + 512 + h * 128 + lane] = f2bf(v0 * rs * p.g_ret[lane] * bf2f(p.gr[(size_t)r * 512 + h * 128 + lane]));
        p.yar[(size_t)r * 1024 + 512 + h * 128 + lane + 64] = f2bf(v1 * rs * p.g_ret[lane + 64] * bf2f(p.gr[(size_t)r * 512 + h * 128 + lane + 64]));
    }
}


__device__ __forceinline__ void ret_stage(LAS char* dst, const bf16_t* src, size_t row_stride, int lg_slots, int npieces, int tid) {
    for (int pc = tid; pc < npieces; pc += NT) {
        const int row = pc >> lg_slots, slot = pc & ((1 << lg_slots) - 1);
        __builtin_amdgcn_global_load_lds((const unsigned*)(src + (size_t)row * row_stride + ((slot ^ (row & 7)) * 8)), (LAS unsigned*)(dst + pc * 16), 16, 0, 0);
    }
}
__device__ __forceinline__ s16x4 ret_tr(const LAS char* img, int RB, int r0, int c0, int fr) {
    const int row = r0 + (fr >> 2), chunk = (c0 >> 3) + ((fr & 3) >> 1);
    return __builtin_amdgcn_ds_read_tr16_b64_v4i16((LAS s16x4*)(img + row * RB + ((chunk ^ (row & 7)) * 16) + (fr & 1) * 8));
}
__device__ __forceinline__ bf16x8 cat8(s16x4 a, s16x4 b) { bf16x8 v; v[0] = a[0]; v[1] = a[1]; v[2] = a[2]; v[3] = a[3]; v[4] = b[0]; v[5] = b[1]; v[6] = b[2]; v[7] = b[3]; return v; }

__device__ __forceinline__ void ret_local_item(const Params& p, char* lds, int it) {
    LAS char* l3 = (LAS char*)lds;
    const int tid = opaque_tid(), lane = tid & 63, wave = tid >> 6, fr = lane & 15, G = lane >> 4;
    {
        const int n = it & 31, h = (it >> 5) & 3, b = it >> 7;
        const size_t r0 = (size_t)b * SEQ + n * 128;
        __syncthreads();
        ret_stage(l3, p.rk + r0 * 256 + h * 64, 256, 3, 1024, tid);
        ret_stage(l3 + 16384, p.rv + r0 * 512 + h * 128, 512, 4, 2048, tid);
        asm volatile("s_waitcnt vmcnt(0)" ::: "memory");
        __syncthreads();
        f32x4 acc[4];
#pragma unroll
        for (int dt = 0; dt < 4; ++dt) acc[dt] = (f32x4){0.f, 0.f, 0.f, 0.f};
#pragma unroll
        for (int js = 0; js < 4; ++js) {
            const int j0 = js * 32 + 4 * G;
            const bf16x8 bfr = cat8(ret_tr(l3 + 16384, 256, j0, wave * 16, fr), ret_tr(l3 + 16384, 256, j0 + 16, wave * 16, fr));
#pragma unroll
            for (int dt = 0; dt < 4; ++dt) {
                const bf16x8 afr = cat8(ret_tr(l3, 128, j0, dt * 16, fr), ret_tr(l3, 128, j0 + 16, dt * 16, fr));
                acc[dt] = __builtin_amdgcn_mfma_f32_16x16x32_bf16(afr, bfr, acc[dt], 0, 0, 0);
            }
        }
        const float sc = exp2f(__log2f(ret_gamma(h)) * 127.f);
        float* out = p.sloc + (size_t)it * 8192 + wave * 16 + fr;
#pragma unroll
        for (int dt = 0; dt < 4; ++dt)
#pragma unroll
            for (int rg = 0; rg < 4; ++rg) out[(dt * 16 + 4 * G + rg) * 128] = acc[dt][rg] * sc;
    }
}

__device__ __forceinline__ void ret_out_item(const Params& p, char* lds, int it) {
    LAS char* l3 = (LAS char*)lds;
    const int tid = opaque_tid(), lane = tid & 63, wave = tid >> 6, fr = lane & 15, G = lane >> 4;
    {
        __syncthreads();
        if (it < 512) {
            const int n = it & 31, h = (it >> 5) & 3, b = it >> 7;
            const size_t r0 = (size_t)b * SEQ + n * 128;
            const float gam = ret_gamma(h);
            ret_stage(l3, p.rk + r0 * 256 + h * 64, 256, 3, 1024, tid);
            ret_stage(l3 + 16384, p.rv + r0 * 512 + h * 128, 512, 4, 2048, tid);
            {
                const float* S = p.spre + (size_t)it * 8192;
                for (int pc = tid; pc < 1024; pc += NT) {
                    const int row = pc >> 4, slot = pc & 15;
                    const float4 a = *(const float4*)(S + row * 128 + slot * 8), c = *(const float4*)(S + row * 128 + slot * 8 + 4);
                    u32x4 v; v[0] = cvt_pk_bf16(a.x * gam, a.y * gam); v[1] = cvt_pk_bf16(a.z * gam, a.w * gam); v[2] = cvt_pk_bf16(c.x * gam, c.y * gam); v[3] = cvt_pk_bf16(c.z * gam, c.w * gam);
                    *(LAS u32x4*)(l3 + 49152 + row * 256 + ((slot ^ (row & 7)) * 16)) = v;
                }
            }
            const size_t ri = r0 + wave * 16 + fr;
            bf16x8 qf[2], qp[2];
#pragma unroll
            for (int ks = 0; ks < 2; ++ks) {
                const bf16_t* qrow = p.rq + ri * 256 + h * 64 + ks * 32;
                qf[ks] = *(const bf16x8*)(qrow + G * 8);
                const s16x4 lo = *(const s16x4*)(qrow + 4 * G), hi = *(const s16x4*)(qrow + 16 + 4 * G);
                qp[ks] = cat8(lo, hi);
            }
            asm volatile("s_waitcnt vmcnt(0)" ::: "memory");
            __syncthreads();
            f32x4 st[8];
#pragma unroll
            for (int jt = 0; jt < 8; ++jt) {
                st[jt] = (f32x4){0.f, 0.f, 0.f, 0.f};
                if (jt <= wave) {
#pragma unroll
                    for (int ks = 0; ks < 2; ++ks) {
                        const int row = jt * 16 + fr;
                        const bf16x8 kf = *(const LAS bf16x8*)(l3 + row * 128 + (((ks * 4 + G) ^ (row & 7)) * 16));
                        st[jt] = __builtin_amdgcn_mfma_f32_16x16x32_bf16(kf, qf[ks], st[jt], 0, 0, 0);
                    }
                    if (jt == wave) {
#pragma unroll
                        for (int rg = 0; rg < 4; ++rg) if (4 * G + rg > fr) st[jt][rg] = 0.f;
                    }
                }
            }
            f32x4 o[8];
#pragma unroll
            for (int et = 0; et < 8; ++et) o[et] = (f32x4){0.f, 0.f, 0.f, 0.f};
#pragma unroll
            for (int js = 0; js < 4; ++js) {
                if (2 * js <= wave) {
                    u32x4 pk;
                    pk[0] = cvt_pk_bf16(st[2 * js][0], st[2 * js][1]); pk[1] = cvt_pk_bf16(st[2 * js][2], st[2 * js][3]);
                    pk[2] = cvt_pk_bf16(st[2 * js + 1][0], st[2 * js + 1][1]); pk[3] = cvt_pk_bf16(st[2 * js + 1][2], st[2 * js + 1][3]);
                    const bf16x8 pf = __builtin_bit_cast(bf16x8, pk);
                    const int j0 = js * 32 + 4 * G;
#pragma unroll
                    for (int et = 0; et < 8; ++et) {
                        const bf16x8 vf = cat8(ret_tr(l3 + 16384, 256, j0, et * 16, fr), ret_tr(l3 + 16384, 256, j0 + 16, et * 16, fr));
                        o[et] = __builtin_amdgcn_mfma_f32_16x16x32_bf16(vf, pf, o[et], 0, 0, 0);
                    }
                }
            }
#pragma unroll
            for (int ks = 0; ks < 2; ++ks) {
                const int d0 = ks * 32 + 4 * G;
#pragma unroll
                for (int et = 0; et < 8; ++et) {
                    const bf16x8 sf = cat8(ret_tr(l3 + 49152, 256, d0, et * 16, fr), ret_tr(l3 + 49152, 256, d0 + 16, et * 16, fr));
                    o[et] = __builtin_amdgcn_mfma_f32_16x16x32_bf16(sf, qp[ks], o[et], 0, 0, 0);
                }
            }
            float ss = 0.f;
#pragma unroll
            for (int et = 0; et < 8; ++et)
#pragma unroll
                for (int rg = 0; rg < 4; ++rg) ss += o[et][rg] * o[et][rg];
            ss += __shfl_xor(ss, 16); ss += __shfl_xor(ss, 32);
            const float rs = rsqrtf(ss * (1.f / 128.f) + EPS);
            float4 grv[8]; uint2 gvv[8];
#pragma unroll
            for (int et = 0; et < 8; ++et) { const int e = et * 16 + 4 * G; grv[et] = *(const float4*)(p.g_ret + e); gvv[et] = *(const uint2*)(p.gr + ri * 512 + h * 128 + e); }
#pragma unroll
            for (int et = 0; et < 8; ++et) {
                const int e = et * 16 + 4 * G;
                const float4 gr = grv[et];
                const uint2 gv = gvv[et];
                uint2 ov;
                ov.x = cvt_pk_bf16(o[et][0] * rs * gr.x * __uint_as_float(gv.x << 16), o[et][1] * rs * gr.y * __uint_as_float(gv.x & 0xffff0000u));
                ov.y = cvt_pk_bf16(o[et][2] * rs * gr.z * __uint_as_float(gv.y << 16), o[et][3] * rs * gr.w * __uint_as_float(gv.y & 0xffff0000u));
                *(uint2*)(p.yar + ri * 1024 + 512 + h * 128 + e) = ov;
            }
        } else {
            const int bh = it - 512, h = bh & 3, b = bh >> 2;
            const size_t r = TP + b;
            float* red = (float*)lds;
            float o = 0.f;
            if (tid < 128) {
                const int e = tid;
                const bf16_t* qr = p.rq + r * 256 + h * 64; const bf16_t* kr = p.rk + r * 256 + h * 64;
                const float* S0 = p.state_ret + (size_t)bh * 8192;
                float qs = 0.f, qk = 0.f;
                for (int d = 0; d < 64; ++d) { const float q = bf2f(qr[d]); qs += q * S0[d * 128 + e]; qk += q * bf2f(kr[d]); }
                o = qs * ret_gamma(h) + qk * bf2f(p.rv[r * 512 + h * 128 + e]);
                const float s2 = wave_sum(o * o);
                if (lane == 0) red[wave] = s2;
            }
            __syncthreads();
            if (tid < 128) {
                const float rs = rsqrtf((red[0] + red[1]) * (1.f / 128.f) + EPS);
                p.yar[r * 1024 + 512 + h * 128 + tid] = f2bf(o * rs * p.g_ret[tid] * bf2f(p.gr[r * 512 + h * 128 + tid]));
            }
        }
    }
}

__device__ __forceinline__ void out_sample(const Params& p, int bid, int nblk) {
    const int tid = opaque_tid(), lane = tid & 63, wave = tid >> 6, fr = lane & 15, G = lane >> 4;
    for (int it = bid * 8 + wave; it < 128; it += nblk * 8) {
        const int mt = it >> 6, nt = it & 63;
        const bf16_t* arow = p.yar + (size_t)(TP + mt * 16 + fr) * 1024 + G * 8;
        const bf16_t* brow = p.bt_out + (size_t)(nt * 16 + fr) * 1024 + G * 8;
        f32x4 acc = {0.f, 0.f, 0.f, 0.f};
#pragma unroll 8
        for (int ks = 0; ks < 32; ++ks) {
            const bf16x8 a = *(const bf16x8*)(arow + ks * 32), b = *(const bf16x8*)(brow + ks * 32);
            acc = __builtin_amdgcn_mfma_f32_16x16x32_bf16(a, b, acc, 0, 0, 0);
        }
        const int c = nt * 16 + fr;
#pragma unroll
        for (int rg = 0; rg < 4; ++rg) {
            const int sb = mt * 16 + 4 * G + rg;
            p.y[(size_t)(TP + sb) * 1024 + c] = p.x_sample[(size_t)sb * 1024 + c] + p.mod[(4 + sb) * 3072 + 2048 + c] * acc[rg];
        }
    }
}
__global__ void __launch_bounds__(NT, 2) k_mega(Params p) {
    extern __shared__ __attribute__((aligned(16))) char lds[];
    const int bid = blockIdx.x, nblk = gridDim.x;
    uint4* xbw = (uint4*)(lds + 147456);
    if (threadIdx.x == 0) *xbw = make_uint4(0u, 0u, 0u, 0u);
    __syncthreads();
    XcdBarrier bar = xcd_barrier_post(p.bar, (volatile LAS unsigned*)xbw);
    p0_adaln(p, lds, bid, nblk); __syncthreads(); p0_weights(p, lds, bid, nblk); __syncthreads(); compress_sample(p, lds, bid, nblk);
    wg_wait(p.bar + 3520, 96u, p.bar + XB_TMO);
    p1_norm(p, lds, bid, nblk);
    xcd_barrier(bar);
    { EpiIn e{&p}; gemm_phase(p.H, p.bt_in, RPAD / 256, NPAD / 256, 1024, lds, bid, nblk, e); }
    if (nblk == 256) compress_seams(p, bid - 142, 114); else compress_seams(p, bid, nblk);
    xcd_barrier(bar);
    {
        volatile int* slot = (volatile int*)(lds + 147456 + 16);
        for (;;) {
            __syncthreads();
            if (threadIdx.x == 0) *slot = (int)__hip_atomic_fetch_add(p.bar + 3456 + 48, 1u, __ATOMIC_RELAXED, __HIP_MEMORY_SCOPE_AGENT);
            __syncthreads();
            const int w = *slot;
            if (w >= 136 + 512) break;
            if (w < 136) compress_prompt_ksplit_item(p, lds, w); else ret_local_item(p, lds, w - 136);
        }
    }
    xcd_barrier(bar);
    p6b_scan(p, bid, nblk); wg_signal(p.bar + 3456, true);
    att_phase(p, lds, bid, nblk);
    ret_out_queue(p, lds, bid, nblk);
    xcd_barrier(bar);
    { EpiOut e{&p}; gemm_phase(p.yar, p.bt_out, TP / 256, 4, 1024, lds, bid, nblk, e); }
    out_sample(p, nblk - 1 - bid, nblk);
}
}

extern "C" void kernel_launch(void* const* d_in, const int* in_sizes, int n_in, void* d_out, int out_size, void* d_ws, size_t ws_size, hipStream_t stream) {
    Params p{};
    p.x_prompt = (const float*)d_in[0]; p.x_sample = (const float*)d_in[1]; p.c_prompt = (const float*)d_in[2]; p.c_sample = (const float*)d_in[3];
    p.cache_cmp = (const float*)d_in[4]; p.cache_slc = (const float*)d_in[5]; p.state_win = (const float*)d_in[6]; p.state_ret = (const float*)d_in[7];
    p.page_table = (const int*)d_in[8];
    p.g_norm = (const float*)d_in[9]; p.w_ada = (const float*)d_in[10]; p.b_ada = (const float*)d_in[11]; p.w_in = (const float*)d_in[12];
    p.g_q = (const float*)d_in[13]; p.g_kc = (const float*)d_in[14]; p.g_ks = (const float*)d_in[15]; p.g_kw = (const float*)d_in[16];
    p.pe_ck = (const float*)d_in[17]; p.w_ck1 = (const float*)d_in[18]; p.w_ck2 = (const float*)d_in[19];
    p.pe_cv = (const float*)d_in[20]; p.w_cv1 = (const float*)d_in[21]; p.w_cv2 = (const float*)d_in[22];
    p.g_ret = (const float*)d_in[23]; p.w_out = (const float*)d_in[24];
    float* o = (float*)d_out;
    p.y = o; o += (size_t)R * 1024;
    p.p_cmp = o; o += (size_t)TP * 256; p.p_slc = o; o += (size_t)TP * 256; p.p_win = o; o += (size_t)4 * 512 * 256; p.p_ret = o; o += (size_t)16 * 8192;
    p.s_cmp = o; o += 32 * 256; p.s_slc = o; o += 32 * 256; p.s_win = o; o += (size_t)32 * 512 * 256; p.s_ret = o; o += (size_t)128 * 8192;
    char* w = (char*)d_ws; size_t off = 0;
    auto take = [&](size_t bytes) { char* q = w + off; off += (bytes + 255) & ~(size_t)255; return q; };
    p.bar = (unsigned*)take(16384);
    p.mod = (float*)take(36 * 3072 * 4);
    p.bt_in = (bf16_t*)take((size_t)NPAD * 1024 * 2);
    p.bt_out = (bf16_t*)take((size_t)1024 * 1024 * 2);
    p.H = (bf16_t*)take((size_t)RPAD * 1024 * 2);
    p.praw = (float*)take((size_t)RPAD * NPAD * 4);
    p.qn = (bf16_t*)take((size_t)R * 512 * 2);
    p.kcr = (bf16_t*)take((size_t)TP * 128 * 2); p.vcr = (bf16_t*)take((size_t)TP * 128 * 2);
    p.ks = (bf16_t*)take((size_t)TP * 128 * 2); p.vs = (bf16_t*)take((size_t)TP * 128 * 2);
    p.kw = (bf16_t*)take((size_t)TP * 128 * 2); p.vw = (bf16_t*)take((size_t)TP * 128 * 2);
    p.gates = (float*)take((size_t)R * 24 * 4);
    p.ga = (bf16_t*)take((size_t)R * 512 * 2); p.gr = (bf16_t*)take((size_t)R * 512 * 2);
    p.rq = (bf16_t*)take((size_t)R * 256 * 2); p.rk = (bf16_t*)take((size_t)R * 256 * 2); p.rv = (bf16_t*)take((size_t)R * 512 * 2);
    p.kc = (bf16_t*)take((size_t)4 * 2 * 256 * 64 * 2); p.vc = (bf16_t*)take((size_t)4 * 2 * 256 * 64 * 2);
    p.kcs = (bf16_t*)take((size_t)32 * 2 * 1024 * 64 * 2); p.vcs = (bf16_t*)take((size_t)32 * 2 * 1024 * 64 * 2);
    p.yar = (bf16_t*)take((size_t)RPAD * 1024 * 2);
    p.sloc = (float*)take((size_t)512 * 8192 * 4); p.spre = (float*)take((size_t)512 * 8192 * 4);
    p.oret = (float*)take((size_t)R * 512 * 4);
    p.w1p = (bf16_t*)take((size_t)2 * 128 * 1024 * 2); p.w2t = (bf16_t*)take((size_t)2 * 64 * 64 * 2); p.b1 = (float*)take(128 * 4);
    p.attb = (float*)take(256);
    p.ropec = (float*)take((size_t)4097 * 32 * 4); p.ropes = (float*)take((size_t)4097 * 32 * 4);
    p.seamA = (float*)take((size_t)32 * 2 * 64 * 2 * 64 * 4); p.seamB = (float*)take((size_t)32 * 2 * 64 * 2 * 64 * 4);
    if (off > ws_size) { fprintf(stderr, "workspace too small: need %zu have %zu\n", off, ws_size); return; }
    static int grid = 0;
    if (grid == 0) {
        int dev = 0, cus = 0, per_cu = 0;
        if (hipGetDevice(&dev) != hipSuccess || hipDeviceGetAttribute(&cus, hipDeviceAttributeMultiprocessorCount, dev) != hipSuccess) { fprintf(stderr, "device query failed\n"); grid = -1; return; }
        if (hipFuncSetAttribute((const void*)k_mega, hipFuncAttributeMaxDynamicSharedMemorySize, LDS_BYTES) != hipSuccess) { fprintf(stderr, "hipFuncSetAttribute failed\n"); grid = -1; return; }
        if (hipOccupancyMaxActiveBlocksPerMultiprocessor(&per_cu, (const void*)k_mega, NT, LDS_BYTES) != hipSuccess || per_cu < 1) { fprintf(stderr, "occupancy query: %d blocks per CU\n", per_cu); grid = -1; return; }
        (void)hipGetLastError();
        grid = cus;
    }
    if (grid < 0) return;
    (void)hipMemsetAsync(p.bar, 0, 16384, stream);
    hipLaunchKernelGGL(k_mega, dim3(grid), dim3(NT), LDS_BYTES, stream, p);
}
```

Baseline: 769.2 us.

## Stage pre-packed compressor weights via async LDS loads and deepen activation prefetch

The sample-compression pass now reads pre-packed bf16 first-layer weights (w1p) straight into LDS using global_load_lds, in 64KB double-buffered quarters. This replaces the per-step fp32 load, convert and scatter into a small ring with a barrier every step. The w1p packing is moved to the start of the kernel and guarded by a new grid-wide signal and wait, so it finishes before compression begins. Activation loads use inline-asm nontemporal loads six steps deep with explicit vmcnt waits, and the LDS reads are batched. Several prefetch and hoisting tweaks in the norm and epilogue paths are also undone. This trades higher LDS use and an extra grid synchronisation for fewer barriers and less conversion work in the hot loop.

```diff
diff --git a/kernel.hip b/kernel.hip
--- a/kernel.hip
+++ b/kernel.hip
@@ -16,7 +16,7 @@
 constexpr int C_Q = 0, C_KC = 512, C_KS = 768, C_KW = 1024, C_BR = 1280, C_GA = 1304, C_RQ = 1816, C_RK = 2072, C_RV = 2328, C_GR = 2840;
 constexpr float EPS = 1e-6f;
 constexpr int NT = 512;
-constexpr int LDS_BYTES = 147456 + 64;
+constexpr int LDS_BYTES = 147456 + 64 + 8192 + 256;
 
 struct Params {
     const float *x_prompt, *x_sample, *c_prompt, *c_sample, *cache_cmp, *cache_slc, *state_win, *state_ret;
@@ -215,6 +215,16 @@
     for (int nn = 0; nn < 64; ++nn) WT[(size_t)(n0 + nn) * K + k0 + lane] = f2bf(scr[lane * 65 + nn]);
     WSYNC();
 }
+__device__ __forceinline__ void p0_w1p(const Params& p, int bid, int nblk) {
+    const size_t gt = (size_t)bid * NT + opaque_tid(), ngt = (size_t)nblk * NT;
+    for (size_t i = gt; i < (size_t)2 * 128 * 1024; i += ngt) {
+        const int kv = (int)(i >> 17), n = (int)(i >> 10) & 127, kp = (int)i & 1023;
+        const int ks = kp >> 5, G = (kp >> 3) & 3, j = kp & 7;
+        const int k = ks * 32 + 16 * (j >> 2) + 4 * G + (j & 3);
+        const int l = (k >> 6) + (n >= 64 ? 16 : 0), d = k & 63, f = n & 63;
+        p.w1p[i] = f2bf((kv ? p.w_cv1 : p.w_ck1)[(size_t)(l * 64 + d) * 64 + f]);
+    }
+}
 __device__ __forceinline__ void p0_weights(const Params& p, char* lds, int bid, int nblk) {
     const int tid = opaque_tid(), lane = tid & 63, wave = tid >> 6;
     float* scr = (float*)lds + wave * (64 * 65);
@@ -252,13 +262,6 @@
         const float gq = wave_max(fabsf(p.g_q[lane])), gc = wave_max(fabsf(p.g_kc[lane])), gs = wave_max(fabsf(p.g_ks[lane])), gw = wave_max(fabsf(p.g_kw[lane]));
         if (lane == 0) { const float k = 8.f * 1.03f * 1.44269504088896f * gq; p.attb[0] = k * gc; p.attb[1] = k * gs; p.attb[2] = k * gw; p.attb[3] = 0.f; }
     }
-    for (size_t i = gt; i < (size_t)2 * 128 * 1024; i += ngt) {
-        const int kv = (int)(i >> 17), n = (int)(i >> 10) & 127, kp = (int)i & 1023;
-        const int ks = kp >> 5, G = (kp >> 3) & 3, j = kp & 7;
-        const int k = ks * 32 + 16 * (j >> 2) + 4 * G + (j & 3);
-        const int l = (k >> 6) + (n >= 64 ? 16 : 0), d = k & 63, f = n & 63;
-        p.w1p[i] = f2bf((kv ? p.w_cv1 : p.w_ck1)[(size_t)(l * 64 + d) * 64 + f]);
-    }
     for (size_t i = gt; i < (size_t)2 * 64 * 64; i += ngt) {
         const int kv = (int)(i >> 12), d = (int)(i >> 6) & 63, f = (int)i & 63;
         p.w2t[i] = f2bf((kv ? p.w_cv2 : p.w_ck2)[f * 64 + d]);
@@ -291,32 +294,23 @@
         __syncthreads();
         const int chunk = *slot;
         if (chunk * 32 >= R) break;
-      float4 xn[4];
-      { const int r = chunk * 32 + wave;
-        if (r < R) { const float* xr = r < TP ? p.x_prompt + (size_t)r * 1024 : p.x_sample + (size_t)(r - TP) * 1024;
-#pragma unroll
-          for (int j = 0; j < 4; ++j) xn[j] = *(const float4*)(xr + j * 256 + lane * 4); } }
       for (int r = chunk * 32 + wave; r < R && r < chunk * 32 + 32; r += 8) {
+        const float* xr = r < TP ? p.x_prompt + (size_t)r * 1024 : p.x_sample + (size_t)(r - TP) * 1024;
         const int mrow = r < TP ? (r >> 12) : 4 + (r - TP);
         const float* shift = p.mod + mrow * 3072, *scale = shift + 1024;
-        float4 v[4], g[4], sc[4], sh[4]; float ss = 0.f;
-#pragma unroll
-        for (int j = 0; j < 4; ++j) { v[j] = xn[j]; const int c = j * 256 + lane * 4; g[j] = *(const float4*)(p.g_norm + c); sc[j] = *(const float4*)(scale + c); sh[j] = *(const float4*)(shift + c); }
-        { const int rn = r + 8;
-          if (rn < R && rn < chunk * 32 + 32) { const float* xr = rn < TP ? p.x_prompt + (size_t)rn * 1024 : p.x_sample + (size_t)(rn - TP) * 1024;
-#pragma unroll
-            for (int j = 0; j < 4; ++j) xn[j] = *(const float4*)(xr + j * 256 + lane * 4); } }
-#pragma unroll
-        for (int j = 0; j < 4; ++j) ss += v[j].x * v[j].x + v[j].y * v[j].y + v[j].z * v[j].z + v[j].w * v[j].w;
+        float4 v[4]; float ss = 0.f;
+#pragma unroll
+        for (int j = 0; j < 4; ++j) { v[j] = *(const float4*)(xr + j * 256 + lane * 4); ss += v[j].x * v[j].x + v[j].y * v[j].y + v[j].z * v[j].z + v[j].w * v[j].w; }
         const float rs = rsqrtf(wave_sum(ss) * (1.f / 1024.f) + EPS);
 #pragma unroll
         for (int j = 0; j < 4; ++j) {
             const int c = j * 256 + lane * 4;
+            const float4 g = *(const float4*)(p.g_norm + c), sc = *(const float4*)(scale + c), sh = *(const float4*)(shift + c);
             ushort4 o;
-            o.x = f2bf(v[j].x * rs * g[j].x * (1.f + sc[j].x) + sh[j].x);
-            o.y = f2bf(v[j].y * rs * g[j].y * (1.f + sc[j].y) + sh[j].y);
-            o.z = f2bf(v[j].z * rs * g[j].z * (1.f + sc[j].z) + sh[j].z);
-            o.w = f2bf(v[j].w * rs * g[j].w * (1.f + sc[j].w) + sh[j].w);
+            o.x = f2bf(v[j].x * rs * g.x * (1.f + sc.x) + sh.x);
+            o.y = f2bf(v[j].y * rs * g.y * (1.f + sc.y) + sh.y);
+            o.z = f2bf(v[j].z * rs * g.z * (1.f + sc.z) + sh.z);
+            o.w = f2bf(v[j].w * rs * g.w * (1.f + sc.w) + sh.w);
             *(ushort4*)(p.H + (size_t)r * 1024 + c) = o;
         }
       }
@@ -411,31 +405,26 @@
 struct EpiOut {
     const Params* p;
     __device__ __forceinline__ void operator()(const f32x4 (&acc)[2][2][4][2], int brow, int bcol, int wr, int wc, int fr, int fq) const {
-        const float* gate = p->mod + (brow >> 12) * 3072 + 2048;
-        float4 gv[2][2];
-#pragma unroll
-        for (int bj = 0; bj < 2; ++bj)
-#pragma unroll
-            for (int nt = 0; nt < 2; ++nt) gv[bj][nt] = *(const float4*)(gate + bcol + bj * HALF + wc * 32 + nt * 16 + 4 * fq);
-        float4 xv[2][2][2];
-#define EPO_LOAD(buf, rg) do { const float* _x = p->x_prompt + (size_t)(brow + ((rg) >> 2) * HALF + wr * 64 + ((rg) & 3) * 16 + fr) * 1024 + bcol + wc * 32 + 4 * fq; \
-        xv[buf][0][0] = *(const float4*)(_x); xv[buf][0][1] = *(const float4*)(_x + 16); xv[buf][1][0] = *(const float4*)(_x + HALF); xv[buf][1][1] = *(const float4*)(_x + HALF + 16); } while (0)
-        EPO_LOAD(0, 0);
-#pragma unroll
-        for (int rg = 0; rg < 8; ++rg) {
-            const int ai = rg >> 2, mt = rg & 3, cur = rg & 1;
-            if (rg + 1 < 8) EPO_LOAD(cur ^ 1, rg + 1);
-            float* yr = p->y + (size_t)(brow + ai * HALF + wr * 64 + mt * 16 + fr) * 1024 + bcol + wc * 32 + 4 * fq;
-#pragma unroll
-            for (int bj = 0; bj < 2; ++bj)
-#pragma unroll
-                for (int nt = 0; nt < 2; ++nt) {
-                    float4 o; o.x = xv[cur][bj][nt].x + gv[bj][nt].x * acc[ai][bj][mt][nt][0]; o.y = xv[cur][bj][nt].y + gv[bj][nt].y * acc[ai][bj][mt][nt][1];
-                    o.z = xv[cur][bj][nt].z + gv[bj][nt].z * acc[ai][bj][mt][nt][2]; o.w = xv[cur][bj][nt].w + gv[bj][nt].w * acc[ai][bj][mt][nt][3];
-                    *(float4*)(yr + bj * HALF + nt * 16) = o;
+#pragma unroll
+        for (int ai = 0; ai < 2; ++ai)
+#pragma unroll
+            for (int mt = 0; mt < 4; ++mt) {
+                const int r = brow + ai * HALF + wr * 64 + mt * 16 + fr;
+                if (r < R) {
+                    const float* xr = r < TP ? p->x_prompt + (size_t)r * 1024 : p->x_sample + (size_t)(r - TP) * 1024;
+                    const float* gate = p->mod + (r < TP ? (r >> 12) : 4 + (r - TP)) * 3072 + 2048;
+#pragma unroll
+                    for (int bj = 0; bj < 2; ++bj)
+#pragma unroll
+                        for (int nt = 0; nt < 2; ++nt) {
+                            const int c = bcol + bj * HALF + wc * 32 + nt * 16 + 4 * fq;
+                            const float4 xv = *(const float4*)(xr + c), gv = *(const float4*)(gate + c);
+                            float4 o; o.x = xv.x + gv.x * acc[ai][bj][mt][nt][0]; o.y = xv.y + gv.y * acc[ai][bj][mt][nt][1];
+                            o.z = xv.z + gv.z * acc[ai][bj][mt][nt][2]; o.w = xv.w + gv.w * acc[ai][bj][mt][nt][3];
+                            *(float4*)(p->y + (size_t)r * 1024 + c) = o;
+                        }
                 }
-        }
-#undef EPO_LOAD
+            }
     }
 };
 
@@ -444,13 +433,6 @@
     __device__ __forceinline__ void operator()(const f32x4 (&acc)[2][2][4][2], int brow, int bcol, int wr, int wc, int fr, int fq) const {
         const int pn = bcol >> 8;
         const Params& P = *p;
-        const bool normt = pn <= 1 || ((pn == 3 || pn == 4) && wc < 2);
-        float4 g4h[2][2];
-        { const float* gn = pn <= 1 ? P.g_q : pn == 3 ? P.g_ks : P.g_kw;
-#pragma unroll
-          for (int bj = 0; bj < 2; ++bj)
-#pragma unroll
-            for (int nt = 0; nt < 2; ++nt) g4h[bj][nt] = normt ? *(const float4*)(gn + bj * 32 + nt * 16 + 4 * fq) : make_float4(1.f, 1.f, 1.f, 1.f); }
 #pragma unroll
         for (int ai = 0; ai < 2; ++ai)
 #pragma unroll
@@ -464,7 +446,7 @@
                 for (int bj = 0; bj < 2; ++bj)
 #pragma unroll
                     for (int nt = 0; nt < 2; ++nt) v[bj][nt] = acc[ai][bj][mt][nt];
-                if (normt) {
+                if (pn <= 1 || ((pn == 3 || pn == 4) && wc < 2)) {
                     float ss = 0.f;
 #pragma unroll
                     for (int bj = 0; bj < 2; ++bj)
@@ -474,11 +456,12 @@
                             for (int rg = 0; rg < 4; ++rg) ss += v[bj][nt][rg] * v[bj][nt][rg];
                     ss += __shfl_xor(ss, 16); ss += __shfl_xor(ss, 32);
                     const float rs = rsqrtf(ss * (1.f / 64.f) + EPS);
+                    const float* gn = pn <= 1 ? P.g_q : pn == 3 ? P.g_ks : P.g_kw;
 #pragma unroll
                     for (int bj = 0; bj < 2; ++bj)
 #pragma unroll
                         for (int nt = 0; nt < 2; ++nt) {
-                            const float4 g4 = g4h[bj][nt];
+                            const float4 g4 = *(const float4*)(gn + bj * 32 + nt * 16 + 4 * fq);
                             v[bj][nt][0] *= rs * g4.x; v[bj][nt][1] *= rs * g4.y; v[bj][nt][2] *= rs * g4.z; v[bj][nt][3] *= rs * g4.w;
                         }
                 }
@@ -651,10 +634,11 @@
     }
 }
 
+constexpr int CMP_HB = 131072, CMP_W2S = 147456 + 64, CMP_B1S = CMP_W2S + 8192;
 __device__ __forceinline__ void compress_setup(const Params& p, char* lds, int kv) {
     const int tid = opaque_tid();
     const float* w1 = kv ? p.w_cv1 : p.w_ck1; const float* pe = kv ? p.pe_cv : p.pe_ck; const float* w2 = kv ? p.w_cv2 : p.w_ck2;
-    bf16_t* w2s = (bf16_t*)(lds + 32768); float* b1s = (float*)(lds + 40960); float* part = (float*)(lds + 41216);
+    bf16_t* w2s = (bf16_t*)(lds + CMP_W2S); float* b1s = (float*)(lds + CMP_B1S); float* part = (float*)(lds + CMP_HB);
     __syncthreads();
     for (int i = tid; i < 4096; i += NT) { const int f = i >> 6, d = i & 63; w2s[d * 64 + f] = f2bf(w2[i]); }
     {
@@ -668,84 +652,109 @@
     if (tid < 64) { float s = 0.f; for (int j = 0; j < 32; ++j) s += part[j * 64 + tid]; b1s[tid] = s; }
     __syncthreads();
 }
-template <bool PIN>
-__device__ __forceinline__ void compress_pass(const Params& p, char* lds, int kv, const CmpTile& T) {
+template <int O>
+__device__ __forceinline__ void cmp_rd4(unsigned a, bf16x8 (&b)[4]) {
+    asm volatile(
+        "ds_read_b128 %0, %4 offset:%5\n\t"
+        "ds_read_b128 %1, %4 offset:%6\n\t"
+        "ds_read_b128 %2, %4 offset:%7\n\t"
+        "ds_read_b128 %3, %4 offset:%8\n\t"
+        "s_waitcnt lgkmcnt(0)"
+        : "=&v"(b[0]), "=&v"(b[1]), "=&v"(b[2]), "=&v"(b[3])
+        : "v"(a), "i"(O), "i"(O + 1024), "i"(O + 2048), "i"(O + 3072) : "memory");
+}
+template <int O0, int O1>
+__device__ __forceinline__ void cmp_lda(const float* a0, const float* a1, f32x4 (&q)[2][2]) {
+    asm volatile("global_load_dwordx4 %0, %4, off offset:%6 nt\n\t"
+                 "global_load_dwordx4 %1, %5, off offset:%6 nt\n\t"
+                 "global_load_dwordx4 %2, %4, off offset:%7 nt\n\t"
+                 "global_load_dwordx4 %3, %5, off offset:%7 nt"
+                 : "=&v"(q[0][0]), "=&v"(q[0][1]), "=&v"(q[1][0]), "=&v"(q[1][1])
+                 : "v"(a0), "v"(a1), "i"(O0), "i"(O1) : "memory");
+}
+template <int N>
+__device__ __forceinline__ void cmp_wait(f32x4 (&q)[2][2]) {
+    asm volatile("s_waitcnt vmcnt(%4)" : "+v"(q[0][0]), "+v"(q[0][1]), "+v"(q[1][0]), "+v"(q[1][1]) : "n"(N) : "memory");
+}
+__device__ __forceinline__ void cmp_stage_wq(const Params& p, LAS char* l3, int kv, int q, int tid) {
+    const int n = tid >> 2, Gp = (tid & 3) ^ ((n >> 2) & 3);
+    const bf16_t* src = p.w1p + ((size_t)kv * 128 + n) * 1024 + q * 256 + Gp * 8;
+    LAS char* dst = l3 + (q & 1) * 65536 + tid * 16;
+#pragma unroll
+    for (int j = 0; j < 8; ++j)
+        __builtin_amdgcn_global_load_lds((const unsigned*)(src + j * 32), (LAS unsigned*)(dst + j * 8192), 16, 0, 0);
+}
+__device__ __forceinline__ void compress_pass_s(const Params& p, char* lds, int kv, int b, int c0w, int seam_idx, bool first, bool more) {
+    LAS char* l3 = (LAS char*)lds;
     const int tid = opaque_tid(), lane = tid & 63, wave = tid >> 6, fr = lane & 15, G = lane >> 4;
-    char* ring = lds;
-    bf16_t* hb = (bf16_t*)(lds + 16384) + wave * 1024;
+    bf16_t* hb = (bf16_t*)(lds + CMP_HB) + wave * 1024;
+    const bf16_t* w2s = (const bf16_t*)(lds + CMP_W2S); const float* b1s = (const float*)(lds + CMP_B1S);
     const float* abase[2];
 #pragma unroll
     for (int i = 0; i < 2; ++i) {
-        const int c = T.c0 + (fr & 7) + 8 * i;
-        if (T.is_sample) { const int pg = p.page_table[T.b * NPAGES + (c >> 3)]; abase[i] = p.cache_cmp + (((size_t)pg * 128 + (c & 7) * 16) * 4 + kv * 2) * 64 + (fr >> 3) * 16 + G * 4; }
-        else abase[i] = p.p_cmp + (((size_t)T.b * SEQ + (size_t)c * 16) * 4 + kv * 2) * 64 + (fr >> 3) * 16 + G * 4;
+        const int c = c0w + (fr & 7) + 8 * i;
+        const int pg = p.page_table[b * NPAGES + (c >> 3)];
+        abase[i] = p.cache_cmp + (((size_t)pg * 128 + (c & 7) * 16) * 4 + kv * 2) * 64 + (fr >> 3) * 16 + G * 4;
     }
     const bool lowl = fr < 8;
-    const bf16_t* w2s = (const bf16_t*)(lds + 32768); const float* b1s = (const float*)(lds + 40960);
-    const int wq_ = tid & 15, wkk = tid >> 4;
-    const float* wsrc = (kv ? p.w_cv1 : p.w_ck1) + (size_t)wkk * 64 + 4 * wq_;
-    const int wdst = (4 * wq_) * 64 + ((((wkk >> 2) & 3) ^ (wq_ & 3)) * 16) + (((wkk >> 4) * 4 + (wkk & 3)) * 2);
+    const unsigned bl = (unsigned)(unsigned long long)l3 + fr * 64 + ((G ^ (fr >> 2)) * 16);
     f32x4 acc[2][8];
 #pragma unroll
     for (int g = 0; g < 2; ++g)
 #pragma unroll
         for (int nt = 0; nt < 8; ++nt) acc[g][nt] = (f32x4){0.f, 0.f, 0.f, 0.f};
-    f32x4 wq[4][2]; f32x4 aq[4][2][2];
-#define CMP_LOADW(u, s) do { const float* _w = wsrc + (((s) >> 1) * 64 + ((s) & 1) * 32) * 64; wq[u][0] = *(const f32x4*)(_w); wq[u][1] = *(const f32x4*)(_w + 65536); } while (0)
-#define CMP_STOREW(slot, u) do { bf16_t* _r = (bf16_t*)(ring + (slot) * 8192 + wdst); \
-        const unsigned _a = cvt_pk_bf16(wq[u][0][0], wq[u][0][1]), _b = cvt_pk_bf16(wq[u][0][2], wq[u][0][3]), _c = cvt_pk_bf16(wq[u][1][0], wq[u][1][1]), _d = cvt_pk_bf16(wq[u][1][2], wq[u][1][3]); \
-        _r[0] = (bf16_t)_a; _r[32] = (bf16_t)(_a >> 16); _r[64] = (bf16_t)_b; _r[96] = (bf16_t)(_b >> 16); \
-        _r[2048] = (bf16_t)_c; _r[2080] = (bf16_t)(_c >> 16); _r[2112] = (bf16_t)_d; _r[2144] = (bf16_t)(_d >> 16); } while (0)
-#define CMP_LOADA(u, s) do { if (T.active) { const int _o = ((s) >> 1) * 256 + ((s) & 1) * 32; \
-        aq[u][0][0] = __builtin_nontemporal_load((const f32x4*)(abase[0] + _o)); aq[u][0][1] = __builtin_nontemporal_load((const f32x4*)(abase[1] + _o)); \
-        aq[u][1][0] = __builtin_nontemporal_load((const f32x4*)(abase[0] + _o + 64)); aq[u][1][1] = __builtin_nontemporal_load((const f32x4*)(abase[1] + _o + 64)); } } while (0)
-#pragma unroll
-    for (int u = 0; u < 4; ++u) { CMP_LOADW(u, u); CMP_LOADA(u, u); }
-    CMP_STOREW(0, 0);
-    __syncthreads();
-#pragma unroll
-    for (int s0 = 0; s0 < 32; s0 += 4) {
-#pragma unroll
-        for (int u = 0; u < 4; ++u) {
-            const int s = s0 + u;
-            CMP_STOREW((s + 1) & 1, (u + 1) & 3);
-            bf16x8 af[2];
-            if (T.active) {
-#pragma unroll
-                for (int g = 0; g < 2; ++g) {
-                    u32x4 t;
-                    f32x4 x0, x1;
-#pragma unroll
-                    for (int e = 0; e < 4; ++e) {
-                        const float give = lowl ? aq[u][g][1][e] : aq[u][g][0][e];
-                        const float recv = __builtin_bit_cast(float, __builtin_amdgcn_mov_dpp(__builtin_bit_cast(int, give), 0x128, 0xF, 0xF, true));
-                        x0[e] = lowl ? aq[u][g][0][e] : recv; x1[e] = lowl ? recv : aq[u][g][1][e];
-                    }
-                    t[0] = cvt_pk_bf16(x0[0], x0[1]); t[1] = cvt_pk_bf16(x0[2], x0[3]);
-                    t[2] = cvt_pk_bf16(x1[0], x1[1]); t[3] = cvt_pk_bf16(x1[2], x1[3]);
-                    af[g] = __builtin_bit_cast(bf16x8, t);
-                }
-            }
-            if (PIN) __builtin_amdgcn_sched_barrier(0);
-            { const int sl = s + 4 < 32 ? s + 4 : 31; CMP_LOADW(u, sl); CMP_LOADA(u, sl); }
-            if (PIN) __builtin_amdgcn_sched_barrier(0);
-            if (T.active) {
-                const char* slab = ring + (s & 1) * 8192;
-#pragma unroll
-                for (int nt = 0; nt < 8; ++nt) {
-                    const int n = nt * 16 + fr;
-                    const bf16x8 bfrag = *(const bf16x8*)(slab + n * 64 + ((G ^ ((n >> 2) & 3)) * 16));
-                    acc[0][nt] = __builtin_amdgcn_mfma_f32_16x16x32_bf16(af[0], bfrag, acc[0][nt], 0, 0, 0);
-                    acc[1][nt] = __builtin_amdgcn_mfma_f32_16x16x32_bf16(af[1], bfrag, acc[1][nt], 0, 0, 0);
-                }
-            }
-            __syncthreads();
-        }
-    }
-#undef CMP_LOADW
-#undef CMP_STOREW
+    f32x4 aq[6][2][2];
+#define CMP_LOADA(u, s) do { const float* _a0 = abase[0] + ((s) >> 1) * 256; const float* _a1 = abase[1] + ((s) >> 1) * 256; \
+        if ((s) & 1) cmp_lda<128, 384>(_a0, _a1, aq[u]); else cmp_lda<0, 256>(_a0, _a1, aq[u]); } while (0)
+#define CMP_WAITA(u, s) do { const int _y = 31 - (s); if (_y >= 5) cmp_wait<20>(aq[u]); else if (_y == 4) cmp_wait<16>(aq[u]); else if (_y == 3) cmp_wait<12>(aq[u]); \
+        else if (_y == 2) cmp_wait<8>(aq[u]); else if (_y == 1) cmp_wait<4>(aq[u]); else cmp_wait<0>(aq[u]); } while (0)
+#pragma unroll
+    for (int u = 0; u < 6; ++u) CMP_LOADA(u, u);
+    if (first) { cmp_stage_wq(p, l3, kv, 0, tid); asm volatile("s_waitcnt vmcnt(0)" ::: "memory"); }
+#pragma unroll
+    for (int s = 0; s < 32; ++s) {
+        const int q = s >> 3, u = s % 6;
+        if ((s & 7) == 0) {
+            asm volatile("" ::: "memory");
+            __builtin_amdgcn_s_barrier();
+            asm volatile("" ::: "memory");
+            if (q < 3 || more) cmp_stage_wq(p, l3, kv, (q + 1) & 3, tid);
+            asm volatile("" ::: "memory");
+        }
+        CMP_WAITA(u, s);
+        bf16x8 af[2];
+#pragma unroll
+        for (int g = 0; g < 2; ++g) {
+            u32x4 t;
+            f32x4 x0, x1;
+#pragma unroll
+            for (int e = 0; e < 4; ++e) {
+                const float give = lowl ? aq[u][g][1][e] : aq[u][g][0][e];
+                const float recv = __builtin_bit_cast(float, __builtin_amdgcn_mov_dpp(__builtin_bit_cast(int, give), 0x128, 0xF, 0xF, true));
+                x0[e] = lowl ? aq[u][g][0][e] : recv; x1[e] = lowl ? recv : aq[u][g][1][e];
+            }
+            t[0] = cvt_pk_bf16(x0[0], x0[1]); t[1] = cvt_pk_bf16(x0[2], x0[3]);
+            t[2] = cvt_pk_bf16(x1[0], x1[1]); t[3] = cvt_pk_bf16(x1[2], x1[3]);
+            af[g] = __builtin_bit_cast(bf16x8, t);
+        }
+        if (s + 6 < 32) CMP_LOADA(u, s + 6);
+        const unsigned a = bl + (q & 1) * 65536 + (s & 7) * 8192;
+        bf16x8 bf[4];
+        cmp_rd4<0>(a, bf);
+#pragma unroll
+        for (int nt = 0; nt < 4; ++nt) {
+            acc[0][nt] = __builtin_amdgcn_mfma_f32_16x16x32_bf16(af[0], bf[nt], acc[0][nt], 0, 0, 0);
+            acc[1][nt] = __builtin_amdgcn_mfma_f32_16x16x32_bf16(af[1], bf[nt], acc[1][nt], 0, 0, 0);
+        }
+        cmp_rd4<4096>(a, bf);
+#pragma unroll
+        for (int nt = 0; nt < 4; ++nt) {
+            acc[0][4 + nt] = __builtin_amdgcn_mfma_f32_16x16x32_bf16(af[0], bf[nt], acc[0][4 + nt], 0, 0, 0);
+            acc[1][4 + nt] = __builtin_amdgcn_mfma_f32_16x16x32_bf16(af[1], bf[nt], acc[1][4 + nt], 0, 0, 0);
+        }
+    }
 #undef CMP_LOADA
-    if (!T.active) return;
+#undef CMP_WAITA
 #pragma unroll
     for (int g = 0; g < 2; ++g) {
         f32x4 pre[4];
@@ -757,13 +766,10 @@
             pre[nt][1] = acc[g][nt][1] + acc[g][4 + nt][2] + bias;
             pre[nt][2] = acc[g][nt][2] + acc[g][4 + nt][3] + bias;
             pre[nt][3] = acc[g][nt][3] + nb0 + bias;
-            if (T.seam_idx >= 0) {
-                if (G == 3) p.seamA[((size_t)T.seam_idx * 2 + g) * 64 + nt * 16 + fr] = acc[g][nt][3];
-                if (G == 0) p.seamB[((size_t)T.seam_idx * 2 + g) * 64 + nt * 16 + fr] = acc[g][4 + nt][0];
-            }
-        }
-        bf16_t* dst = T.is_sample ? (kv ? p.vcs : p.kcs) + ((size_t)(T.b * 2 + g) * 1024 + T.c0) * 64
-                                  : (kv ? p.vc : p.kc) + ((size_t)(T.b * 2 + g) * 256 + T.c0) * 64;
+            if (G == 3) p.seamA[((size_t)seam_idx * 2 + g) * 64 + nt * 16 + fr] = acc[g][nt][3];
+            if (G == 0) p.seamB[((size_t)seam_idx * 2 + g) * 64 + nt * 16 + fr] = acc[g][4 + nt][0];
+        }
+        bf16_t* dst = (kv ? p.vcs : p.kcs) + ((size_t)(b * 2 + g) * 1024 + c0w) * 64;
         cmp_second_layer(p, kv, pre, hb, w2s, dst, lane);
     }
 }
@@ -773,11 +779,12 @@
     int kv_set = -1;
     for (int pass = bid; pass < 512; pass += nblk) {
         const int P = pass & 7, kv = (pass >> 3) & 1, b = pass >> 4;
-        CmpTile T; T.active = 1; T.b = b; T.c0 = P * 128 + wave * 16; T.is_sample = 1;
-        T.seam_idx = (b * 2 + kv) * 64 + (T.c0 >> 4);
-        if (kv != kv_set) { compress_setup(p, lds, kv); kv_set = kv; }
-        __syncthreads();
-        compress_pass<false>(p, lds, kv, T);
+        const int c0w = P * 128 + wave * 16;
+        const bool first = kv != kv_set;
+        if (first) { compress_setup(p, lds, kv); kv_set = kv; }
+        const int nxt = pass + nblk;
+        const bool more = nxt < 512 && ((nxt >> 3) & 1) == kv;
+        compress_pass_s(p, lds, kv, b, c0w, (b * 2 + kv) * 64 + (c0w >> 4), first, more);
     }
 }
 
@@ -855,17 +862,6 @@
         ((kv ? p.vcs : p.kcs) + ((size_t)(b * 2 + g) * 1024 + 16 * Tt + 15) * 64)[lane] = f2bf(o);
     }
 }
-__device__ __forceinline__ void compress_prompt(const Params& p, char* lds, int bid, int nblk) {
-    const int wave = opaque_tid() >> 6;
-    for (int pass = bid; pass < 18; pass += nblk) {
-        const int kv = pass / 9, pp = pass % 9, tile = pp * 8 + wave;
-        CmpTile T; T.active = tile < 68; T.b = T.active ? tile / 17 : 0; T.c0 = T.active ? (tile % 17) * 15 : 0; T.is_sample = 0; T.seam_idx = -1;
-        compress_setup(p, lds, kv);
-        __syncthreads();
-        compress_pass<false>(p, lds, kv, T);
-    }
-}
-
 template <typename T>
 __device__ __forceinline__ void attend64(const float* qs, float* pl, const T* kbase, const T* vbase, size_t stride, bool valid, int lane, float (&m)[4], float (&l)[4], float (&o)[4]) {
     float s[4] = {0.f, 0.f, 0.f, 0.f};
@@ -1270,13 +1266,10 @@
     const float* gt = p.gates + r * 24 + g * 12 + h * 3;
     const float g0 = gt[0], g1 = gt[1] / ls, g2 = gt[2] / lw;
     const int colb = (g * 4 + h) * 64;
-    uint2 gavv[4];
-#pragma unroll
-    for (int dt = 0; dt < 4; ++dt) gavv[dt] = *(const uint2*)(p.ga + r * 512 + colb + dt * 16 + G * 4);
 #pragma unroll
     for (int dt = 0; dt < 4; ++dt) {
         const int d = dt * 16 + G * 4;
-        const uint2 gav = gavv[dt];
+        const uint2 gav = *(const uint2*)(p.ga + r * 512 + colb + d);
         float v[4];
 #pragma unroll
         for (int rg = 0; rg < 4; ++rg) v[rg] = g0 * oc[dt][rg] + g1 * os[dt][rg] + g2 * ow[dt][rg];
@@ -1688,14 +1681,11 @@
                 for (int rg = 0; rg < 4; ++rg) ss += o[et][rg] * o[et][rg];
             ss += __shfl_xor(ss, 16); ss += __shfl_xor(ss, 32);
             const float rs = rsqrtf(ss * (1.f / 128.f) + EPS);
-            float4 grv[8]; uint2 gvv[8];
-#pragma unroll
-            for (int et = 0; et < 8; ++et) { const int e = et * 16 + 4 * G; grv[et] = *(const float4*)(p.g_ret + e); gvv[et] = *(const uint2*)(p.gr + ri * 512 + h * 128 + e); }
 #pragma unroll
             for (int et = 0; et < 8; ++et) {
                 const int e = et * 16 + 4 * G;
-                const float4 gr = grv[et];
-                const uint2 gv = gvv[et];
+                const float4 gr = *(const float4*)(p.g_ret + e);
+                const uint2 gv = *(const uint2*)(p.gr + ri * 512 + h * 128 + e);
                 uint2 ov;
                 ov.x = cvt_pk_bf16(o[et][0] * rs * gr.x * __uint_as_float(gv.x << 16), o[et][1] * rs * gr.y * __uint_as_float(gv.x & 0xffff0000u));
                 ov.y = cvt_pk_bf16(o[et][2] * rs * gr.z * __uint_as_float(gv.y << 16), o[et][3] * rs * gr.w * __uint_as_float(gv.y & 0xffff0000u));
@@ -1752,7 +1742,10 @@
     if (threadIdx.x == 0) *xbw = make_uint4(0u, 0u, 0u, 0u);
     __syncthreads();
     XcdBarrier bar = xcd_barrier_post(p.bar, (volatile LAS unsigned*)xbw);
-    p0_adaln(p, lds, bid, nblk); __syncthreads(); p0_weights(p, lds, bid, nblk); __syncthreads(); compress_sample(p, lds, bid, nblk);
+    p0_w1p(p, bid, nblk); wg_signal(p.bar + 3536, true);
+    p0_adaln(p, lds, bid, nblk); __syncthreads(); p0_weights(p, lds, bid, nblk); __syncthreads();
+    wg_wait(p.bar + 3536, (unsigned)nblk, p.bar + XB_TMO);
+    compress_sample(p, lds, bid, nblk);
     wg_wait(p.bar + 3520, 96u, p.bar + XB_TMO);
     p1_norm(p, lds, bid, nblk);
     xcd_barrier(bar);
```

Result: no change. 761.4 us (-1.0%).
